# Kernel tuning notes

Hardware: AMD Instinct MI355X
Metric: run time of the kernel (lower is better)

The kernel has to match this reference:

```python
"""Hybrid bidirectional encoder block (Hymba-style parallel head groups).

One layer:  h = RMSNorm(x);  [q|k|v|u] = h @ W_in  (one combined input projection)
  head group A (half the mixing width, 8 heads x 64): 2-D neighbourhood attention over the
      token grid (row = t // 64, col = t % 64), window min(8, ROWS) x 16 clamped inside the grid,
      per-head QK RMS-norm, learned per-head relative-position bias over the 2-D offset.
  head group B (other half, 4 channel groups x 128): multi-scale centred mean pooling
      (windows 2/4/8/16, cumulative-sum form, border windows average valid positions only)
      minus the token, per-group linear map, learned per-channel scale.
  x = x + concat(A, B) @ W_out;   x = x + SwiGLU(RMSNorm(x)).
Inputs: x (BATCH, SEQ, D_MODEL) float32 plus per-layer parameters stacked on a leading DEPTH axis.
Output: (BATCH, SEQ, D_MODEL).
"""
import jax, jax.numpy as jnp
from jax import lax

D_MODEL = 1024
BATCH = 16
SEQ = 4096
DEPTH = 1

GRID_W = 64
NA_WIDTH = D_MODEL // 2
NA_HEADS = 8
NA_HEAD_DIM = NA_WIDTH // NA_HEADS
WIN_ROWS_MAX = 8
WIN_COLS = 16
POOL_WIDTH = D_MODEL - NA_WIDTH
POOL_WINDOWS = (2, 4, 8, 16)
POOL_GROUPS = len(POOL_WINDOWS)
POOL_GROUP_DIM = POOL_WIDTH // POOL_GROUPS
MIX_WIDTH = NA_WIDTH + POOL_WIDTH
IN_WIDTH = 3 * NA_WIDTH + POOL_WIDTH
D_FF = -(-8 * D_MODEL // (3 * 256)) * 256
EPS = 1e-6


def rms_norm(x, g):
    xf = x.astype(jnp.float32)
    y = xf * lax.rsqrt(jnp.mean(xf * xf, axis=-1, keepdims=True) + EPS)
    return (y * g.astype(jnp.float32)).astype(x.dtype)


def neighbourhood_attention(q, k, v, rpb):
    B, T, H, Dh = q.shape
    rows = T // GRID_W
    wr = min(WIN_ROWS_MAX, rows)
    q = q.reshape(B, rows, GRID_W, H, Dh)
    k = k.reshape(B, rows, GRID_W, H, Dh)
    v = v.reshape(B, rows, GRID_W, H, Dh)
    row_start = jnp.clip(jnp.arange(rows) - wr // 2, 0, rows - wr)
    cols = jnp.arange(GRID_W)
    col_idx = jnp.clip(cols - WIN_COLS // 2, 0, GRID_W - WIN_COLS)[:, None] + jnp.arange(WIN_COLS)
    col_rel = col_idx - cols[:, None] + (WIN_COLS - 1)
    rpb_cols = rpb.astype(jnp.float32)[:, :, col_rel]
    scale = Dh ** -0.5

    def one_row(r):
        rs = row_start[r]
        kb = lax.dynamic_slice_in_dim(k, rs, wr, axis=1)
        vb = lax.dynamic_slice_in_dim(v, rs, wr, axis=1)
        kg = kb[:, :, col_idx]
        vg = vb[:, :, col_idx]
        qr = lax.dynamic_index_in_dim(q, r, axis=1, keepdims=False)
        row_rel = rs + jnp.arange(wr) - r + (WIN_ROWS_MAX - 1)
        bias = jnp.transpose(rpb_cols[:, row_rel], (0, 2, 1, 3))
        s = jnp.einsum('bqhd,bwqkhd->bhqwk', qr, kg,
                       preferred_element_type=jnp.float32) * scale + bias[None]
        p = jax.nn.softmax(s.reshape(B, H, GRID_W, wr * WIN_COLS), axis=-1)
        p = p.reshape(B, H, GRID_W, wr, WIN_COLS).astype(v.dtype)
        return jnp.einsum('bhqwk,bwqkhd->bqhd', p, vg)

    out = lax.map(one_row, jnp.arange(rows))
    return jnp.moveaxis(out, 0, 1).reshape(B, T, H * Dh)


def multiscale_pool(u, w_pool, pool_scale):
    B, T, C = u.shape
    uf = u.astype(jnp.float32)
    csum = jnp.concatenate([jnp.zeros((B, 1, C), jnp.float32), jnp.cumsum(uf, axis=1)], axis=1)
    t = jnp.arange(T)
    outs = []
    for g, w in enumerate(POOL_WINDOWS):
        sl = slice(g * POOL_GROUP_DIM, (g + 1) * POOL_GROUP_DIM)
        lo = jnp.clip(t - w // 2, 0, T)
        hi = jnp.clip(t + w // 2, 0, T)
        cg = csum[:, :, sl]
        mean = (cg[:, hi] - cg[:, lo]) / (hi - lo).astype(jnp.float32)[:, None]
        outs.append(mean - uf[:, :, sl])
    d = jnp.stack(outs, axis=2).astype(u.dtype)
    y = jnp.einsum('btgc,gcd->btgd', d, w_pool).reshape(B, T, C)
    return y * pool_scale


def setup_inputs(seed: int = 0) -> dict:
    key = jax.random.key(seed)
    ks = jax.random.split(key, 14)
    f32 = jnp.float32
    nrm = lambda k, shape, fan_in: jax.random.normal(k, shape, f32) * fan_in ** -0.5
    gain = lambda k, shape: 1.0 + 0.02 * jax.random.normal(k, shape, f32)
    return {
        "x": jax.random.normal(ks[0], (BATCH, SEQ, D_MODEL), f32),
        "norm1_g": gain(ks[1], (DEPTH, D_MODEL)),
        "w_in": nrm(ks[2], (DEPTH, D_MODEL, IN_WIDTH), D_MODEL),
        "q_norm_g": gain(ks[3], (DEPTH, NA_HEAD_DIM)),
        "k_norm_g": gain(ks[4], (DEPTH, NA_HEAD_DIM)),
        "rpb": 0.1 * jax.random.normal(ks[5], (DEPTH, NA_HEADS, 2 * WIN_ROWS_MAX - 1, 2 * WIN_COLS - 1), f32),
        "w_pool": nrm(ks[6], (DEPTH, POOL_GROUPS, POOL_GROUP_DIM, POOL_GROUP_DIM), POOL_GROUP_DIM),
        "pool_scale": gain(ks[7], (DEPTH, POOL_WIDTH)),
        "w_out": nrm(ks[8], (DEPTH, MIX_WIDTH, D_MODEL), MIX_WIDTH),
        "norm2_g": gain(ks[9], (DEPTH, D_MODEL)),
        "w_gate": nrm(ks[10], (DEPTH, D_MODEL, D_FF), D_MODEL),
        "w_up": nrm(ks[11], (DEPTH, D_MODEL, D_FF), D_MODEL),
        "w_down": nrm(ks[12], (DEPTH, D_FF, D_MODEL), D_FF),
    }


def reference(x, norm1_g, w_in, q_norm_g, k_norm_g, rpb, w_pool, pool_scale, w_out,
              norm2_g, w_gate, w_up, w_down):
    B, T, _ = x.shape
    for l in range(DEPTH):
        h = rms_norm(x, norm1_g[l])
        proj = h @ w_in[l]
        q = proj[..., :NA_WIDTH].reshape(B, T, NA_HEADS, NA_HEAD_DIM)
        k = proj[..., NA_WIDTH:2 * NA_WIDTH].reshape(B, T, NA_HEADS, NA_HEAD_DIM)
        v = proj[..., 2 * NA_WIDTH:3 * NA_WIDTH].reshape(B, T, NA_HEADS, NA_HEAD_DIM)
        u = proj[..., 3 * NA_WIDTH:]
        q = rms_norm(q, q_norm_g[l])
        k = rms_norm(k, k_norm_g[l])
        a = neighbourhood_attention(q, k, v, rpb[l])
        p = multiscale_pool(u, w_pool[l], pool_scale[l])
        x = x + jnp.concatenate([a, p], axis=-1) @ w_out[l]
        h2 = rms_norm(x, norm2_g[l])
        x = x + (jax.nn.silu(h2 @ w_gate[l]) * (h2 @ w_up[l])) @ w_down[l]
    return x
```

## Files before the change

### kernel.hip

```cpp
#include <hip/hip_runtime.h>
#include <cstdio>
#include <cstdint>

#define LAS __attribute__((address_space(3)))
#define GAS __attribute__((address_space(1)))
typedef unsigned short bf16_t;
typedef short bf16x8 __attribute__((ext_vector_type(8)));
typedef short s16x4 __attribute__((ext_vector_type(4)));
typedef float f32x4 __attribute__((ext_vector_type(4)));
typedef float f32x2 __attribute__((ext_vector_type(2)));
typedef unsigned u32x4 __attribute__((ext_vector_type(4)));
typedef unsigned u32x2 __attribute__((ext_vector_type(2)));
constexpr int KMIX = 768;
typedef int i32x4 __attribute__((ext_vector_type(4)));
typedef int i32x8 __attribute__((ext_vector_type(8)));

constexpr int BATCH = 16, SEQ = 4096, D = 1024, M = BATCH * SEQ;
constexpr int NA = 512, NHEAD = 8, HD = 64, NIN = 2048, FF = 2816, NGU = 2 * FF;
constexpr float EPS = 1e-6f;
constexpr float LOG2E = 1.4426950408889634f;

__host__ __device__ __forceinline__ size_t tl_off(int row, int k, int K) { return ((((size_t)(row >> 4) * (size_t)(K >> 5)) + (size_t)(k >> 5)) << 9) + (size_t)((row & 15) * 32 + (k & 31)); }

__device__ __forceinline__ unsigned cvt_pk_bf16(float lo, float hi) { unsigned r; asm volatile("v_cvt_pk_bf16_f32 %0, %1, %2" : "=v"(r) : "v"(lo), "v"(hi)); return r; }

namespace pg8 {
constexpr int BM = 256, BK = 64, HALF = 128, HTB = HALF * BK * 2, STAGE_BYTES = 8 * HTB, NXCD = 8, WGM = 8;

__host__ __device__ __forceinline__ int lds_byte(int r, int c) { const int st = (r >> 4) * 2 + (c >> 5), rr = r & 15, cc = c & 31, ob = rr * 64 + cc * 2; return st * 1024 + (ob ^ (((ob >> 9) & 1) << 5)); }
__host__ __device__ __forceinline__ void stage_rc(int b, int& R, int& C) { const int st = b / 1024, sb = b % 1024, swz = sb ^ (((sb >> 9) & 1) << 5); R = (st >> 1) * 16 + swz / 64; C = (st & 1) * 32 + (swz % 64) / 2; }
__host__ __device__ __forceinline__ int perm32(int rho) { const int n = rho >> 4, i = rho & 15; return 8 * (i >> 2) + 4 * n + (i & 3); }

struct Unit { int pm, pn; };
struct Gemm { const bf16_t* A; const bf16_t* Bt; int M, N, K; unsigned sw8 = 0x7f7f7f7fu, sa8 = 0x7f7f7f7fu; };

struct StaticOrder {
    int nM, nN, nwg, G, c, wgm;
    __host__ __device__ void init(int M_, int N_, int G_, int c_, int wgm_ = WGM) { nM = M_ / BM; nN = N_ / BM; nwg = nM * nN; G = G_; c = c_; wgm = wgm_; }
    __host__ __device__ bool next(int i, Unit& u) const {
        const long L = (long)i * G + c; if (L >= nwg) return false;
        int wgid = (int)L; { const int q = nwg / NXCD, r = nwg % NXCD, xcd = wgid % NXCD, off = wgid / NXCD; wgid = (xcd < r ? xcd * (q + 1) : r * (q + 1) + (xcd - r) * q) + off; }
        const int nig = wgm * nN, gid = wgid / nig, fm = gid * wgm, gsz = (nM - fm) < wgm ? (nM - fm) : wgm;
        u.pm = fm + ((wgid % nig) % gsz); u.pn = (wgid % nig) / gsz; return true;
    }
    __device__ __forceinline__ void a_ready(const Unit&) const {}
    __device__ __forceinline__ void done(const Unit&) const {}
};

struct RevOrder : StaticOrder {
    __host__ __device__ bool next(int i, Unit& u) const { const bool ok = StaticOrder::next(i, u); if (ok) u.pm = nM - 1 - u.pm; return ok; }
};


struct EpiIn {
    static constexpr bool PERM = true, AFTER_DRAIN = false, LOADS_FIRST = false;
    bf16_t* QKVZ; const LAS float* gl; int pn0;
    __device__ __forceinline__ void operator()(const f32x4 (&acc)[2][2][4][2], const Unit& u, int wr, int wc, int fr, int fq) const {
        const int pn = u.pn + pn0, kind = pn >> 1;
        const int row0 = u.pm * BM + wr * 64 + fr;
        const int head = 4 * (pn & 1) + wc; const size_t rstride = kind < 3 ? HD : NA;
        bf16_t* base = QKVZ + (size_t)kind * ((size_t)M * NA) + 8 * fq
                     + (kind < 3 ? ((size_t)((row0 >> 12) * NHEAD + head) * SEQ + (row0 & (SEQ - 1))) * HD : (size_t)row0 * NA + head * HD);
        if (kind < 2) {
            const LAS float* g = gl + 64 * kind + 8 * fq;
            f32x4 gv[2][2];
#pragma unroll
            for (int bj = 0; bj < 2; ++bj)
#pragma unroll
                for (int n = 0; n < 2; ++n) gv[bj][n] = *(const LAS f32x4*)(g + 32 * bj + 4 * n);
            float ss[8];
#pragma unroll
            for (int i = 0; i < 8; ++i) { const int ai = i >> 2, m = i & 3; float a = 0.f;
#pragma unroll
                for (int bj = 0; bj < 2; ++bj)
#pragma unroll
                    for (int n = 0; n < 2; ++n) { const f32x4 v = acc[ai][bj][m][n]; a += (v[0] * v[0] + v[1] * v[1]) + (v[2] * v[2] + v[3] * v[3]); }
                ss[i] = a; }
#pragma unroll
            for (int i = 0; i < 8; ++i) ss[i] += __shfl_xor(ss[i], 16);
#pragma unroll
            for (int i = 0; i < 8; ++i) ss[i] += __shfl_xor(ss[i], 32);
#pragma unroll
            for (int i = 0; i < 8; ++i) { const int ai = i >> 2, m = i & 3;
                bf16_t* rowp = base + (size_t)(ai * HALF + m * 16) * rstride;
                const float r = __builtin_amdgcn_rsqf(ss[i] * (1.0f / 64.0f) + EPS);
#pragma unroll
                for (int bj = 0; bj < 2; ++bj) {
                    const f32x4 v0 = acc[ai][bj][m][0] * r * gv[bj][0], v1 = acc[ai][bj][m][1] * r * gv[bj][1];
                    u32x4 w; w.x = cvt_pk_bf16(v0[0], v0[1]); w.y = cvt_pk_bf16(v0[2], v0[3]); w.z = cvt_pk_bf16(v1[0], v1[1]); w.w = cvt_pk_bf16(v1[2], v1[3]);
                    *(u32x4*)(rowp + bj * 32) = w; }
            }
        } else {
#pragma unroll
            for (int ai = 0; ai < 2; ++ai)
#pragma unroll
                for (int m = 0; m < 4; ++m) {
                    bf16_t* rowp = base + (size_t)(ai * HALF + m * 16) * rstride;
#pragma unroll
                    for (int bj = 0; bj < 2; ++bj) {
                        const f32x4 v0 = acc[ai][bj][m][0], v1 = acc[ai][bj][m][1];
                        u32x4 w; w.x = cvt_pk_bf16(v0[0], v0[1]); w.y = cvt_pk_bf16(v0[2], v0[3]); w.z = cvt_pk_bf16(v1[0], v1[1]); w.w = cvt_pk_bf16(v1[2], v1[3]);
                        *(u32x4*)(rowp + bj * 32) = w; }
                }
        }
    }
};

struct EpiOut {
    static constexpr bool PERM = true, AFTER_DRAIN = false, LOADS_FIRST = true;
    const bf16_t* XN; const float* rrow; const float* g1; bf16_t* XB; float* ss;
    __device__ __forceinline__ void operator()(const f32x4 (&acc)[2][2][4][2], const Unit& u, int wr, int wc, int fr, int fq) const {
        const int row0 = u.pm * BM + wr * 64 + fr, col0 = u.pn * BM + wc * 32 + 8 * fq;
        const size_t off0 = (size_t)row0 * D + col0;
        const bf16_t* __restrict__ xp = XN + tl_off(row0, col0, D); bf16_t* __restrict__ bp = XB + tl_off(row0, col0, D);
        f32x4 gi[2][2];
#pragma unroll
        for (int bj = 0; bj < 2; ++bj)
#pragma unroll
            for (int n = 0; n < 2; ++n) { const f32x4 gv = *(const f32x4*)(g1 + col0 + bj * HALF + 4 * n);
                gi[bj][n] = (f32x4){__builtin_amdgcn_rcpf(gv[0]), __builtin_amdgcn_rcpf(gv[1]), __builtin_amdgcn_rcpf(gv[2]), __builtin_amdgcn_rcpf(gv[3])}; }
        u32x4 xa[8][2]; float rr[8], part[8];
#pragma unroll
        for (int i = 0; i < 8; ++i) rr[i] = rrow[row0 + (i >> 2) * HALF + (i & 3) * 16];
#define EO_LOAD(i) do { const size_t o_ = (size_t)((((i) >> 2) * 8 + ((i) & 3)) * (D / 32)) * 512; xa[i][0] = *(const u32x4*)(xp + o_); xa[i][1] = *(const u32x4*)(xp + o_ + 4 * 512); } while (0)
        EO_LOAD(0); EO_LOAD(1); EO_LOAD(2); EO_LOAD(3);
        asm volatile("" ::: "memory");
#pragma unroll
        for (int i = 0; i < 8; ++i) { const int ai = i >> 2, m = i & 3; const size_t o_ = (size_t)(ai * HALF + m * 16) * D; float p = 0.f;
#pragma unroll
            for (int bj = 0; bj < 2; ++bj) { const u32x4 w_ = xa[i][bj];
                const f32x4 x0 = {__builtin_bit_cast(float, w_.x << 16), __builtin_bit_cast(float, w_.x & 0xffff0000u), __builtin_bit_cast(float, w_.y << 16), __builtin_bit_cast(float, w_.y & 0xffff0000u)};
                const f32x4 x1 = {__builtin_bit_cast(float, w_.z << 16), __builtin_bit_cast(float, w_.z & 0xffff0000u), __builtin_bit_cast(float, w_.w << 16), __builtin_bit_cast(float, w_.w & 0xffff0000u)};
                const f32x4 v0 = acc[ai][bj][m][0] + x0 * (gi[bj][0] * rr[i]), v1 = acc[ai][bj][m][1] + x1 * (gi[bj][1] * rr[i]);
                u32x4 w; w.x = cvt_pk_bf16(v0[0], v0[1]); w.y = cvt_pk_bf16(v0[2], v0[3]); w.z = cvt_pk_bf16(v1[0], v1[1]); w.w = cvt_pk_bf16(v1[2], v1[3]);
                *(u32x4*)(bp + (size_t)((ai * 8 + m) * (D / 32) + 4 * bj) * 512) = w;
                p += (v0[0] * v0[0] + v0[1] * v0[1]) + (v0[2] * v0[2] + v0[3] * v0[3]) + (v1[0] * v1[0] + v1[1] * v1[1]) + (v1[2] * v1[2] + v1[3] * v1[3]); }
            part[i] = p;
            if (i + 4 < 8) { EO_LOAD((i + 4) & 7); }
            asm volatile("" ::: "memory"); }
#undef EO_LOAD
#pragma unroll
        for (int i = 0; i < 8; ++i) part[i] += __shfl_xor(part[i], 16);
#pragma unroll
        for (int i = 0; i < 8; ++i) part[i] += __shfl_xor(part[i], 32);
        if (fq == 0) {
#pragma unroll
            for (int i = 0; i < 8; ++i) atomicAdd(ss + row0 + (i >> 2) * HALF + (i & 3) * 16, part[i]);
        }
    }
};

struct EpiGU {
    static constexpr bool PERM = true, AFTER_DRAIN = false, LOADS_FIRST = true;
    bf16_t* ACT; const float* ss;
    __device__ __forceinline__ void operator()(const f32x4 (&acc)[2][2][4][2], const Unit& u, int wr, int wc, int fr, int fq) const {
        const int row0 = u.pm * BM + wr * 64 + fr, col0 = u.pn * HALF + wc * 32 + 8 * fq;
        float sv[8];
#pragma unroll
        for (int i = 0; i < 8; ++i) sv[i] = ss[row0 + (i >> 2) * HALF + (i & 3) * 16];
        asm volatile("" ::: "memory");
#pragma unroll
        for (int i = 0; i < 8; ++i) { const int ai = i >> 2, m = i & 3;
            const float rstd = __builtin_amdgcn_rsqf(sv[i] * (1.0f / (float)D) + EPS), ne = -LOG2E * rstd, r2 = rstd * rstd;
            unsigned w[4];
#pragma unroll
            for (int n = 0; n < 2; ++n)
#pragma unroll
                for (int h = 0; h < 2; ++h) {
                    const f32x2 g = {acc[ai][0][m][n][2 * h], acc[ai][0][m][n][2 * h + 1]}, up = {acc[ai][1][m][n][2 * h], acc[ai][1][m][n][2 * h + 1]};
                    const f32x2 t = g * ne; f32x2 e; e.x = __builtin_amdgcn_exp2f(t.x); e.y = __builtin_amdgcn_exp2f(t.y);
                    const f32x2 d = e + 1.0f; f32x2 r; r.x = __builtin_amdgcn_rcpf(d.x); r.y = __builtin_amdgcn_rcpf(d.y);
                    const f32x2 a = (g * up) * (r * r2);
                    w[2 * n + h] = cvt_pk_bf16(a.x, a.y); }
            *(u32x4*)(ACT + tl_off(row0 + ai * HALF + m * 16, col0, FF)) = (u32x4){w[0], w[1], w[2], w[3]};
        }
    }
};

struct EpiDown {
    static constexpr bool PERM = true, AFTER_DRAIN = false, LOADS_FIRST = true;
    const bf16_t* XB; float* out;
    __device__ __forceinline__ void operator()(const f32x4 (&acc)[2][2][4][2], const Unit& u, int wr, int wc, int fr, int fq) const {
        const int row0 = u.pm * BM + wr * 64 + fr, col0 = u.pn * BM + wc * 32 + 8 * fq;
        const size_t off0 = (size_t)row0 * D + col0;
        const bf16_t* __restrict__ bp = XB + tl_off(row0, col0, D); float* __restrict__ op = out + off0;
        u32x4 xa[8][2];
#define ED_LOAD(i) do { const size_t o_ = (size_t)((((i) >> 2) * 8 + ((i) & 3)) * (D / 32)) * 512; xa[i][0] = *(const u32x4*)(bp + o_); xa[i][1] = *(const u32x4*)(bp + o_ + 4 * 512); } while (0)
        ED_LOAD(0); ED_LOAD(1); ED_LOAD(2); ED_LOAD(3);
        asm volatile("" ::: "memory");
#pragma unroll
        for (int i = 0; i < 8; ++i) { const int ai = i >> 2, m = i & 3; const size_t o_ = (size_t)(ai * HALF + m * 16) * D;
#pragma unroll
            for (int bj = 0; bj < 2; ++bj) { const u32x4 w = xa[i][bj];
                const f32x4 r0 = {__builtin_bit_cast(float, w.x << 16), __builtin_bit_cast(float, w.x & 0xffff0000u), __builtin_bit_cast(float, w.y << 16), __builtin_bit_cast(float, w.y & 0xffff0000u)};
                const f32x4 r1 = {__builtin_bit_cast(float, w.z << 16), __builtin_bit_cast(float, w.z & 0xffff0000u), __builtin_bit_cast(float, w.w << 16), __builtin_bit_cast(float, w.w & 0xffff0000u)};
                *(f32x4*)(op + o_ + bj * HALF) = acc[ai][bj][m][0] + r0; *(f32x4*)(op + o_ + bj * HALF + 4) = acc[ai][bj][m][1] + r1; }
            if (i + 4 < 8) { ED_LOAD((i + 4) & 7); }
            asm volatile("" ::: "memory"); }
#undef ED_LOAD
    }
};

constexpr int ALL8 = 1 << 20;
template <class Epi, class Sched, bool ALIGN_EPI = false, bool SP2 = false, bool A_TILED = true, int NT8 = 0>
__device__ __forceinline__ void gemm_phase(LAS unsigned char* lds, const Gemm g, const Sched& S, const Epi& E) {
    static_assert(SP2, "only the two-MMA-blocks-per-barrier schedule is kept");
    int tid_ = threadIdx.x; asm volatile("" : "+v"(tid_));
    const int tid = tid_, wid = __builtin_amdgcn_readfirstlane(tid >> 6), lane = tid & 63, wr = wid >> 2, wc = wid & 3, fr = lane & 15, fq = lane >> 4;
    const int K = g.K, nt = K / BK;
    unsigned voffA[2], voffB[2];
#pragma unroll
    for (int i = 0; i < 2; ++i) { int R, C; stage_rc(tid * 16 + i * 8192, R, C); const int Rb = Epi::PERM ? ((R & ~31) + perm32(R & 31)) : R;
        voffA[i] = A_TILED ? (unsigned)tl_off(R, C, K) * 2u : (unsigned)(R * K + C) * 2u; voffB[i] = (unsigned)tl_off(Rb, C, K) * 2u; }
    const size_t kstepA = A_TILED ? (size_t)2048 : (size_t)(BK * 2), kstepB = 2048;
    const size_t hstep = (size_t)HALF * K * 2;
    const size_t tstep = 2 * hstep;
    const unsigned ldsw = (unsigned)wid * 1024u;
    const int aoff = lds_byte(wr * 64 + fr, fq * 8), boff = lds_byte(wc * 32 + fr, fq * 8);
#define PG8_SA(b, h) (((b) * 2 + (h)) * HTB)
#define PG8_SB(b, h) ((4 + (b) * 2 + (h)) * HTB)
#define PG8_STAGE(bufoff, gbase, voff) do { _Pragma("unroll") for (int _i = 0; _i < 2; ++_i) \
        __builtin_amdgcn_global_load_lds((const unsigned*)((const char*)(gbase) + (voff)[_i]), (LAS unsigned*)(lds + (bufoff) + ldsw + _i * 8192), 16, 0, 0); } while (0)
#define PG8_LDA(dst, b, h) do { _Pragma("unroll") for (int m = 0; m < 4; ++m) _Pragma("unroll") for (int k = 0; k < 2; ++k) dst[m][k] = *(const LAS bf16x8*)(lds + PG8_SA(b, h) + aoff + m * 2048 + k * 1024); } while (0)
#define PG8_LDB(dst, b, h) do { _Pragma("unroll") for (int n = 0; n < 2; ++n) _Pragma("unroll") for (int k = 0; k < 2; ++k) dst[n][k] = *(const LAS bf16x8*)(lds + PG8_SB(b, h) + boff + n * 2048 + k * 1024); } while (0)
#define PG8_CAT8(lo, hi) __builtin_shufflevector(__builtin_bit_cast(i32x4, lo), __builtin_bit_cast(i32x4, hi), 0, 1, 2, 3, 4, 5, 6, 7)
#define PG8_MMA(F8, ai, bj, At, Bt) do { __builtin_amdgcn_s_setprio(1); \
        if constexpr (F8) { _Pragma("unroll") for (int m = 0; m < 4; ++m) _Pragma("unroll") for (int n = 0; n < 2; ++n) \
            asm volatile("v_mfma_scale_f32_16x16x128_f8f6f4 %0, %1, %2, %0, %3, %4 op_sel_hi:[0,0,0]" : "+v"(acc[ai][bj][m][n]) : "v"(PG8_CAT8(Bt[n][0], Bt[n][1])), "v"(PG8_CAT8(At[m][0], At[m][1])), "v"(sc8w), "v"(sc8a)); } \
        else { _Pragma("unroll") for (int m = 0; m < 4; ++m) _Pragma("unroll") for (int n = 0; n < 2; ++n) _Pragma("unroll") for (int k = 0; k < 2; ++k) \
            acc[ai][bj][m][n] = __builtin_amdgcn_mfma_f32_16x16x32_bf16(Bt[n][k], At[m][k], acc[ai][bj][m][n], 0, 0, 0); } \
        __builtin_amdgcn_s_setprio(0); } while (0)
#define PG8_WAIT_V(n) asm volatile("s_waitcnt vmcnt(" #n ")" ::: "memory")
#define PG8_WAIT_L(n) asm volatile("s_waitcnt lgkmcnt(" #n ")" ::: "memory")
#define PG8_BAR __builtin_amdgcn_s_barrier()
#define PG8_SCHED __builtin_amdgcn_sched_barrier(0)
    const unsigned sc8w = g.sw8, sc8a = g.sa8;
    Unit cur, nxt; int ui = 0;
    if (!S.next(0, cur)) return;
    f32x4 acc[2][2][4][2];
#pragma unroll
    for (int a = 0; a < 2; ++a)
#pragma unroll
        for (int b = 0; b < 2; ++b)
#pragma unroll
            for (int m = 0; m < 4; ++m)
#pragma unroll
                for (int n = 0; n < 2; ++n) acc[a][b][m][n] = (f32x4){0.f, 0.f, 0.f, 0.f};
    bf16x8 At[4][2], B0[2][2], B1[2][2];
    const char* cA = (const char*)g.A + (size_t)cur.pm * tstep; const char* cB = (const char*)g.Bt + (size_t)cur.pn * tstep;
    S.a_ready(cur);
    PG8_STAGE(PG8_SB(0, 0), cB, voffB); PG8_STAGE(PG8_SB(0, 1), cB + hstep, voffB); PG8_STAGE(PG8_SA(0, 0), cA, voffA); PG8_STAGE(PG8_SA(0, 1), cA + hstep, voffA);
    if (wr == 1) PG8_BAR;
    PG8_WAIT_V(2); PG8_BAR;
    PG8_STAGE(PG8_SB(1, 0), cB + kstepB, voffB); PG8_STAGE(PG8_SA(1, 0), cA + kstepA, voffA); PG8_STAGE(PG8_SB(1, 1), cB + hstep + kstepB, voffB);
    PG8_WAIT_V(6); PG8_BAR;
    for (;;) {
        const bool has_next = S.next(ui + 1, nxt);
        const char* nA = has_next ? (const char*)g.A + (size_t)nxt.pm * tstep : cA; const char* nB = has_next ? (const char*)g.Bt + (size_t)nxt.pn * tstep : cB;
#define PG8_ITER_X(F8, WV) { \
            const bool last = (t == nt - 2); \
            const char* a1 = cA + (size_t)(t + 1) * kstepA; \
            const char* a2 = last ? nA : cA + (size_t)(t + 2) * kstepA; const char* b2 = last ? nB : cB + (size_t)(t + 2) * kstepB; \
            const char* a3 = a2 + kstepA; const char* b3 = b2 + kstepB; \
            if (last && has_next) S.a_ready(nxt); \
            PG8_LDB(B0, 0, 0); PG8_LDB(B1, 0, 1); PG8_SCHED; PG8_LDA(At, 0, 0); PG8_STAGE(PG8_SA(1, 1), a1 + hstep, voffA); \
            WV; PG8_WAIT_L(0); PG8_BAR; PG8_MMA(F8, 0, 0, At, B0); PG8_MMA(F8, 0, 1, At, B1); PG8_BAR; PG8_SCHED; \
            PG8_LDA(At, 0, 1); PG8_STAGE(PG8_SB(0, 0), b2, voffB); PG8_STAGE(PG8_SB(0, 1), b2 + hstep, voffB); PG8_STAGE(PG8_SA(0, 0), a2, voffA); \
            WV; PG8_WAIT_L(0); PG8_BAR; PG8_MMA(F8, 1, 0, At, B0); PG8_MMA(F8, 1, 1, At, B1); PG8_BAR; PG8_SCHED; \
            PG8_LDB(B0, 1, 0); PG8_LDB(B1, 1, 1); PG8_SCHED; PG8_LDA(At, 1, 0); PG8_STAGE(PG8_SA(0, 1), a2 + hstep, voffA); \
            WV; PG8_WAIT_L(0); PG8_BAR; PG8_MMA(F8, 0, 0, At, B0); PG8_MMA(F8, 0, 1, At, B1); PG8_BAR; PG8_SCHED; \
            PG8_LDA(At, 1, 1); PG8_STAGE(PG8_SB(1, 0), b3, voffB); PG8_STAGE(PG8_SB(1, 1), b3 + hstep, voffB); PG8_STAGE(PG8_SA(1, 0), a3, voffA); \
            PG8_WAIT_V(8); PG8_WAIT_L(0); PG8_BAR; PG8_MMA(F8, 1, 0, At, B0); PG8_MMA(F8, 1, 1, At, B1); PG8_BAR; PG8_SCHED; }
#define PG8_ITER(F8) PG8_ITER_X(F8, PG8_WAIT_V(8))
#define PG8_ITER_FIRST(F8) PG8_ITER_X(F8, (void)0)
        int t = 0;
        const bool peel = Epi::LOADS_FIRST && (ui > 0);
        if constexpr (NT8 > 0) { const int nt8 = NT8 < nt ? NT8 : nt;
            if (peel) { PG8_ITER_FIRST(true) t = 2; }
            _Pragma("nounroll") for (; t < nt8; t += 2) PG8_ITER(true)
            if constexpr (NT8 < ALL8) asm volatile("s_nop 15\n\ts_nop 15" ::: "memory"); }
        if constexpr (NT8 < ALL8) {
            if constexpr (NT8 == 0) { if (peel) { PG8_ITER_FIRST(false) t = 2; } }
            _Pragma("nounroll") for (; t < nt; t += 2) PG8_ITER(false) }
        if constexpr (NT8 > 0) asm volatile("s_nop 15\n\ts_nop 15\n\ts_nop 15" ::: "memory");
        if constexpr (ALIGN_EPI) { if (wr == 0) PG8_BAR; }
        if constexpr (!Epi::AFTER_DRAIN) { int fr_ = fr, fq_ = fq; asm volatile("" : "+v"(fr_), "+v"(fq_));
            E(acc, cur, wr, wc, fr_, fq_); S.done(cur); }
        if (!has_next) break;
#pragma unroll
        for (int a = 0; a < 2; ++a)
#pragma unroll
            for (int b = 0; b < 2; ++b)
#pragma unroll
                for (int m = 0; m < 4; ++m)
#pragma unroll
                    for (int n = 0; n < 2; ++n) acc[a][b][m][n] = (f32x4){0.f, 0.f, 0.f, 0.f};
        cur = nxt; cA = nA; cB = nB; ++ui;
        if constexpr (ALIGN_EPI) { if (wr == 1) PG8_BAR; }
    }
    PG8_WAIT_V(0);
    if constexpr (!ALIGN_EPI) { if (wr == 0) PG8_BAR; }
    PG8_BAR;
#undef PG8_SA
#undef PG8_SB
#undef PG8_STAGE
#undef PG8_LDA
#undef PG8_LDB
#undef PG8_MMA
#undef PG8_ITER
#undef PG8_ITER_X
#undef PG8_ITER_FIRST
#undef PG8_CAT8
#undef PG8_WAIT_V
#undef PG8_WAIT_L
#undef PG8_BAR
#undef PG8_SCHED
}
}

constexpr int NWAVES = 8;
#ifndef MK_N_LAUNCHES
#define MK_N_LAUNCHES 1
#endif
constexpr int N_LAUNCHES = MK_N_LAUNCHES;
constexpr int PER_PHASE = 6;
#ifndef PG8_SP2
#define PG8_SP2 true
#endif

constexpr size_t MiB = 1u << 20;
constexpr size_t WS_CTL = 0, CTL_ZERO_BYTES = 1 * MiB;
constexpr size_t WS_WIN = 2 * MiB;
constexpr size_t WS_WOUT = 6 * MiB;
constexpr size_t WS_WGU = 8 * MiB;
constexpr size_t WS_WDN = 20 * MiB;
constexpr size_t WS_XN = 32 * MiB;
constexpr size_t WS_QKVZ = 160 * MiB;
constexpr size_t WS_ACT = 416 * MiB;
constexpr size_t WS_XB = 768 * MiB;
constexpr size_t WS_XN8 = 896 * MiB;
constexpr size_t WS_WIN8 = 960 * MiB;
constexpr size_t WS_END = 962 * MiB;
static_assert(WS_WGU + (size_t)NGU * D * 2 <= WS_WDN && WS_WDN + (size_t)D * FF * 2 <= WS_XN && WS_ACT + (size_t)M * FF * 2 <= WS_END, "d_ws map");
constexpr int CW_BAR = 4096;
constexpr int CW_SS = 65536;
static_assert((size_t)(CW_SS + 2 * M) * 4 <= CTL_ZERO_BYTES, "ss, rrow inside the control region");

constexpr int RING_OFF = 0, RING_BYTES = 131072;
constexpr int LDSCTL_OFF = 157696, MISC_OFF = LDSCTL_OFF + 320;
constexpr int LDS_GAIN_OFF = LDSCTL_OFF + 512;
constexpr int LDS_BYTES = 163840;

typedef GAS unsigned gu32;
#define RLX_AGENT __ATOMIC_RELAXED, __HIP_MEMORY_SCOPE_AGENT
#define LDS_WAIT() asm volatile("s_waitcnt lgkmcnt(0)" ::: "memory")
__device__ __forceinline__ unsigned f2bf(float f) { unsigned u = __builtin_bit_cast(unsigned, f); return (u + 0x7fffu + ((u >> 16) & 1u)) >> 16; }
__device__ __forceinline__ unsigned pk2(float lo, float hi) { return f2bf(lo) | (f2bf(hi) << 16); }
__device__ __forceinline__ float bflo(unsigned w) { return __builtin_bit_cast(float, w << 16); }
__device__ __forceinline__ float bfhi(unsigned w) { return __builtin_bit_cast(float, w & 0xffff0000u); }

#define XB_TMO      128
#define XB_XCNT(j)  (256  + 64 * (j))
#define XB_XSUB(j)  (1280 + 64 * (j))
#define XB_XGEN(j)  (2304 + 64 * (j))
#define XB_TOP      3328
#define XB_TOPGEN   3392
#define XCD_BAR_WORDS 3456
#define XB_SPIN_CAP (1u << 18)

__device__ __forceinline__ unsigned xb_ld(unsigned* p)              { return __hip_atomic_load(p, __ATOMIC_RELAXED, __HIP_MEMORY_SCOPE_AGENT); }
__device__ __forceinline__ unsigned xb_add(unsigned* p, unsigned v) { return __hip_atomic_fetch_add(p, v, __ATOMIC_RELAXED, __HIP_MEMORY_SCOPE_AGENT); }
__device__ __forceinline__ unsigned xb_xcc_id() { return (unsigned)__builtin_amdgcn_s_getreg((3 << 11) | 20) & 0xFu; }
#define XB_SPIN(cond, bar) do { unsigned _sp = 0; while (cond) { __builtin_amdgcn_s_sleep(1); \
    if ((++_sp & 255u) == 0u) { if (xb_ld(&(bar)[XB_TMO])) break; if (_sp > XB_SPIN_CAP) { atomicAdd(&(bar)[XB_TMO], 1u); break; } } } } while (0)

struct XcdBarrier { unsigned* bar; unsigned x; volatile LAS unsigned* st; };

__device__ __forceinline__ XcdBarrier xcd_barrier_post(unsigned* bar, volatile LAS unsigned* st) {
    XcdBarrier b; b.bar = bar; b.x = xb_xcc_id(); b.st = st;
    if (threadIdx.x == 0) (void)xb_add(&bar[XB_XCNT(b.x)], 1u);
    return b;
}
__device__ __forceinline__ void xcd_barrier_complete(unsigned* bar, unsigned x, unsigned& nloc, unsigned& nx) {
    const unsigned G = gridDim.x * gridDim.y * gridDim.z;
    unsigned sum, cnt, mine, sp = 0u;
    for (;;) {
        sum = 0u; cnt = 0u; mine = 0u;
#pragma unroll
        for (unsigned j = 0; j < 16; ++j) { const unsigned c = xb_ld(&bar[XB_XCNT(j)]); sum += c; cnt += (c > 0u) ? 1u : 0u; mine = (j == x) ? c : mine; }
        if (sum == G) break;
        __builtin_amdgcn_s_sleep(1);
        if ((++sp & 255u) == 0u) { if (xb_ld(&bar[XB_TMO])) break; if (sp > XB_SPIN_CAP) { atomicAdd(&bar[XB_TMO], 1u); break; } }
    }
    nloc = mine > 0u ? mine : 1u; nx = cnt > 0u ? cnt : 1u;
}
__device__ __forceinline__ void xcd_barrier(const XcdBarrier& b) {
    asm volatile("s_waitcnt vmcnt(0)" ::: "memory");
    __syncthreads();
    if (threadIdx.x == 0) {
        unsigned* bar = b.bar;
        __builtin_amdgcn_s_waitcnt(0);
        unsigned nloc = b.st[0], nx = b.st[1];
        if (nloc == 0u) { xcd_barrier_complete(bar, b.x, nloc, nx); b.st[0] = nloc; b.st[1] = nx; }
        const unsigned old = xb_add(&bar[XB_XSUB(b.x)], 1u);
        const unsigned gen = old / nloc;
        if (old + 1u == (gen + 1u) * nloc) {
            __builtin_amdgcn_fence(__ATOMIC_RELEASE, "agent");
            asm volatile("s_waitcnt vmcnt(0)" ::: "memory");
            const unsigned og = xb_add(&bar[XB_TOP], 1u);
            const unsigned tg = og / nx;
            if (og + 1u == (tg + 1u) * nx) xb_add(&bar[XB_TOPGEN], 1u);
            else XB_SPIN(xb_ld(&bar[XB_TOPGEN]) == tg, bar);
            __builtin_amdgcn_fence(__ATOMIC_ACQUIRE, "agent");
            xb_add(&bar[XB_XGEN(b.x)], 1u);
            asm volatile("s_waitcnt vmcnt(0)" ::: "memory");
        } else {
            XB_SPIN(xb_ld(&bar[XB_XGEN(b.x)]) == gen, bar);
            __builtin_amdgcn_fence(__ATOMIC_ACQUIRE, "agent");
            asm volatile("s_waitcnt vmcnt(0)" ::: "memory");
        }
    }
    __syncthreads();
}

struct Frame {
    LAS unsigned char* lds;
    volatile LAS unsigned* MISC;
    gu32* ctl;
    int tid, lane, wave;
    int vcu, G;
    const float *x, *g1, *w_in, *gq, *gk, *rpb, *w_pool, *pscale, *w_out, *g2, *w_gate, *w_up, *w_down;
    float* out;
    bf16_t *Win_t, *Wout_t, *Wgu_t, *Wdn_t;
    bf16_t *XN, *QKVZ, *XB, *ACT;
    unsigned char *XN8, *Win8;
    float* ss; float* rrow; bf16_t* MIX;
};

__device__ __forceinline__ float wave_sum(float v) {
#pragma unroll
    for (int o = 1; o < 64; o <<= 1) v += __shfl_xor(v, o);
    return v;
}

__device__ __forceinline__ void p0_tile_out(bf16_t* WT, int K, int drow0, int k0, LAS float* scr, int lane) {
    LDS_WAIT(); asm volatile("" ::: "memory");
    const int c = lane & 7;
#pragma unroll
    for (int j = 0; j < 4; ++j) { const int n = (lane >> 3) + 8 * j; const LAS float* s = scr + (8 * c) * 33 + n;
        u32x4 o; o.x = pk2(s[0 * 33], s[1 * 33]); o.y = pk2(s[2 * 33], s[3 * 33]); o.z = pk2(s[4 * 33], s[5 * 33]); o.w = pk2(s[6 * 33], s[7 * 33]);
        *(GAS u32x4*)(WT + tl_off(drow0 + n, k0 + 8 * c, K)) = o; }
    LDS_WAIT(); asm volatile("" ::: "memory");
}
__device__ __forceinline__ unsigned pk4_fp8(float a, float b, float c, float d) {
    unsigned w = 0; w = (unsigned)__builtin_amdgcn_cvt_pk_fp8_f32(a, b, (int)w, false); w = (unsigned)__builtin_amdgcn_cvt_pk_fp8_f32(c, d, (int)w, true); return w; }
__device__ __forceinline__ size_t tl8_off(int row, int k, int K) { return (size_t)tl_off(row, k >> 1, K >> 1) * 2 + (k & 1); }
__device__ __forceinline__ void p0_tile_out8(unsigned char* W8, int K, int drow0, int k0, LAS float* scr, int lane) {
    LDS_WAIT(); asm volatile("" ::: "memory");
    const int c = lane & 7;
#pragma unroll
    for (int j = 0; j < 4; ++j) { const int n = (lane >> 3) + 8 * j; const LAS float* s = scr + (8 * c) * 33 + n;
        u32x2 o; o.x = pk4_fp8(32.f * s[0 * 33], 32.f * s[1 * 33], 32.f * s[2 * 33], 32.f * s[3 * 33]); o.y = pk4_fp8(32.f * s[4 * 33], 32.f * s[5 * 33], 32.f * s[6 * 33], 32.f * s[7 * 33]);
        *(GAS u32x2*)(W8 + tl8_off(drow0 + n, k0 + 8 * c, K)) = o; }
    LDS_WAIT(); asm volatile("" ::: "memory");
}
__device__ __forceinline__ void p0_transpose_item(const float* W, int ldw, int K, int k0, int n0, const float* gkv, bf16_t* WT, int drow0, LAS float* scr, int lane) {
#pragma unroll
    for (int i = 0; i < 32; ++i) { const int kk = 2 * i + (lane >> 5); float v = W[(size_t)(k0 + kk) * ldw + n0 + (lane & 31)]; if (gkv) v *= gkv[k0 + kk]; scr[kk * 33 + (lane & 31)] = v; }
    p0_tile_out(WT, K, drow0, k0, scr, lane);
}
__device__ __forceinline__ void p0_fold_item(const float* w_in, const float* w_pool, const float* pscale, int k0, int n0z, bf16_t* WT, int drow0, int lane) {
    const int n = lane & 31, kh = lane >> 5, g = n0z >> 7, d = (n0z & 127) + n;
    float acc[4] = {0.f, 0.f, 0.f, 0.f};
    const float* wrow = w_in + (size_t)(k0 + 4 * kh) * NIN + 3 * NA + 128 * g;
    const float* wp = w_pool + (size_t)g * 128 * 128 + d;
#pragma unroll 8
    for (int c4 = 0; c4 < 32; ++c4) {
        const float p0 = wp[(4 * c4 + 0) * 128], p1 = wp[(4 * c4 + 1) * 128], p2 = wp[(4 * c4 + 2) * 128], p3 = wp[(4 * c4 + 3) * 128];
#pragma unroll
        for (int i = 0; i < 4; ++i) { const f32x4 w = *(const f32x4*)(wrow + (size_t)i * NIN + 4 * c4); acc[i] += (w[0] * p0 + w[1] * p1) + (w[2] * p2 + w[3] * p3); }
    }
    const float ps = pscale[n0z + n];
    float hi[4];
#pragma unroll
    for (int i = 0; i < 4; ++i) { acc[i] *= ps; hi[i] = __shfl(acc[i], (lane + 32) & 63); }
    if (lane < 32) { u32x4 o; o.x = pk2(acc[0], acc[1]); o.y = pk2(acc[2], acc[3]); o.z = pk2(hi[0], hi[1]); o.w = pk2(hi[2], hi[3]);
        *(GAS u32x4*)(WT + tl_off(drow0 + n, k0, D)) = o; }
}
__device__ __forceinline__ int win_drow(int n0) { const int pn = n0 >> 8, c = n0 & 255; return 256 * pn + 128 * ((c >> 5) & 1) + 32 * (c >> 6); }

template <int R> __device__ __forceinline__ void rms_rows(const float* x, const f32x4 (&gg)[4], bf16_t* XN, unsigned char* XN8, float* rrow, int m0, int lane) {
    f32x4 v[R][4]; float s[R];
#pragma unroll
    for (int r = 0; r < R; ++r) { const GAS f32x4* xr = (const GAS f32x4*)(x + (size_t)(m0 + r) * D) + lane;
#pragma unroll
        for (int j = 0; j < 4; ++j) v[r][j] = xr[64 * j]; }
#pragma unroll
    for (int r = 0; r < R; ++r) { float a = 0.f;
#pragma unroll
        for (int j = 0; j < 4; ++j) a += (v[r][j].x * v[r][j].x + v[r][j].y * v[r][j].y) + (v[r][j].z * v[r][j].z + v[r][j].w * v[r][j].w);
        s[r] = a; }
#pragma unroll
    for (int o = 1; o < 64; o <<= 1) {
#pragma unroll
        for (int r = 0; r < R; ++r) s[r] += __shfl_xor(s[r], o); }
#pragma unroll
    for (int r = 0; r < R; ++r) { const float ms = s[r] * (1.f / D) + EPS, rstd = __builtin_amdgcn_rsqf(ms);
        if (lane == 0) rrow[m0 + r] = ms * rstd;
        bf16_t* orow = XN + tl_off(m0 + r, 4 * lane, D);
#pragma unroll
        for (int j = 0; j < 4; ++j) *(GAS unsigned long long*)(orow + (size_t)j * 8 * 512) = (unsigned long long)pk2(v[r][j].x * rstd * gg[j].x, v[r][j].y * rstd * gg[j].y) | ((unsigned long long)pk2(v[r][j].z * rstd * gg[j].z, v[r][j].w * rstd * gg[j].w) << 32);
        unsigned char* orow8 = XN8 + tl8_off(m0 + r, 4 * lane, D);
#pragma unroll
        for (int j = 0; j < 4; ++j) *(GAS unsigned*)(orow8 + (size_t)j * 4 * 1024) = pk4_fp8(v[r][j].x * rstd * gg[j].x, v[r][j].y * rstd * gg[j].y, v[r][j].z * rstd * gg[j].z, v[r][j].w * rstd * gg[j].w); }
}

struct P0Item { const float* W; const float* gk; bf16_t* WT; unsigned char* W8; int ldw, K, k0, n0, drow0, ko; };
__device__ __forceinline__ void p0_prologue(Frame& F) {
    LAS float* scr = (LAS float*)(F.lds + RING_OFF + F.wave * 16384);
    const int gw = F.vcu * NWAVES + F.wave, NGW = F.G * NWAVES, lane = F.lane;
    constexpr int KB = D / 64;
    constexpr int I_QKV = KB * (3 * NA / 32), I_O = KB * (D / 32), I_G = KB * (FF / 32), I_DN = (FF / 64) * (D / 32);
    constexpr int NITEMS = I_QKV + I_O + 2 * I_G + I_DN;
    for (int it = gw; it < (D / 8) * (NA / 32); it += NGW) { const int nb = it & 15, kb = it >> 4; p0_fold_item(F.w_in, F.w_pool, F.pscale, 8 * kb, 32 * nb, F.Win_t, win_drow(3 * NA + 32 * nb), lane); }
    f32x4 gg[4];
#pragma unroll
    for (int j = 0; j < 4; ++j) gg[j] = *((const f32x4*)F.g1 + lane + 64 * j);
    const int RPW = (M + F.G - 1) / F.G, rbeg = F.vcu * RPW, rend = (rbeg + RPW) < M ? (rbeg + RPW) : M, nb8 = (rend - rbeg) / 8;
    volatile LAS unsigned* tick = F.MISC + 16;
    int it = gw; bool rows_left = true;
    while (it < NITEMS || rows_left) {
        const bool has_item = it < NITEMS; P0Item I{};
        if (has_item) {
            int r = it;
            if (r < I_QKV) { const int nb = r % (3 * NA / 32), kb = r / (3 * NA / 32); I = P0Item{F.w_in, nullptr, nullptr, F.Win8, NIN, D, 64 * kb, 32 * nb, win_drow(32 * nb), 64 * kb}; }
            else if ((r -= I_QKV) < I_O) { const int nb = r % (D / 32), kb = r / (D / 32); I = kb < 8 ? P0Item{F.w_out, nullptr, nullptr, (unsigned char*)F.Wout_t, D, 2 * KMIX, 64 * kb, 32 * nb, 32 * nb, 64 * kb}
                                                                                                   : P0Item{F.w_out, nullptr, F.Wout_t, nullptr, D, KMIX, 64 * kb, 32 * nb, 32 * nb, 64 * kb - 256}; }
            else if ((r -= I_O) < 2 * I_G) { const int up = r >= I_G; if (up) r -= I_G; const int nb = r % (FF / 32), kb = r / (FF / 32), n0 = 32 * nb;
                I = P0Item{up ? F.w_up : F.w_gate, F.g2, F.Wgu_t, nullptr, FF, D, 64 * kb, n0, 256 * (n0 >> 7) + (n0 & 127) + 128 * up, 64 * kb}; }
            else { r -= 2 * I_G; const int nb = r % (D / 32), kb = r / (D / 32); I = P0Item{F.w_down, nullptr, F.Wdn_t, nullptr, D, FF, 64 * kb, 32 * nb, 32 * nb, 64 * kb}; }
        }
        float wv[32];
        if (has_item) {
#pragma unroll
            for (int i = 0; i < 32; ++i) { const int kk = 2 * i + (lane >> 5); wv[i] = I.W[(size_t)(I.k0 + kk) * I.ldw + I.n0 + (lane & 31)]; }
        }
        int m0 = 0;
        if (rows_left) { unsigned t = 0; if (lane == 0) t = __hip_atomic_fetch_add((LAS unsigned*)tick, 1u, __ATOMIC_RELAXED, __HIP_MEMORY_SCOPE_WORKGROUP);
            t = __builtin_amdgcn_readfirstlane(t); rows_left = (int)t < nb8; m0 = rbeg + 8 * (int)t; }
        f32x4 v[8][4];
        if (rows_left) {
#pragma unroll
            for (int r = 0; r < 8; ++r) { const GAS f32x4* xr = (const GAS f32x4*)(F.x + (size_t)(m0 + r) * D) + lane;
#pragma unroll
                for (int j = 0; j < 4; ++j) v[r][j] = xr[64 * j]; }
        }
        if (has_item) {
            if (I.gk) {
#pragma unroll
                for (int i = 0; i < 32; ++i) wv[i] *= I.gk[I.k0 + 2 * i + (lane >> 5)];
            }
#pragma unroll
            for (int i = 0; i < 32; ++i) scr[(2 * i + (lane >> 5)) * 33 + (lane & 31)] = wv[i];
            if (I.W8) p0_tile_out8(I.W8, I.K, I.drow0, I.ko, scr, lane); else p0_tile_out(I.WT, I.K, I.drow0, I.ko, scr, lane);
        }
        if (rows_left) {
            float s[8];
#pragma unroll
            for (int r = 0; r < 8; ++r) { float a = 0.f;
#pragma unroll
                for (int j = 0; j < 4; ++j) a += (v[r][j].x * v[r][j].x + v[r][j].y * v[r][j].y) + (v[r][j].z * v[r][j].z + v[r][j].w * v[r][j].w);
                s[r] = a; }
#pragma unroll
            for (int o = 1; o < 64; o <<= 1) {
#pragma unroll
                for (int r = 0; r < 8; ++r) s[r] += __shfl_xor(s[r], o); }
#pragma unroll
            for (int r = 0; r < 8; ++r) { const float ms = s[r] * (1.f / D) + EPS, rstd = __builtin_amdgcn_rsqf(ms);
                if (lane == 0) F.rrow[m0 + r] = ms * rstd;
                bf16_t* orow = F.XN + tl_off(m0 + r, 4 * lane, D);
#pragma unroll
                for (int j = 0; j < 4; ++j) *(GAS unsigned long long*)(orow + (size_t)j * 8 * 512) = (unsigned long long)pk2(v[r][j].x * rstd * gg[j].x, v[r][j].y * rstd * gg[j].y) | ((unsigned long long)pk2(v[r][j].z * rstd * gg[j].z, v[r][j].w * rstd * gg[j].w) << 32);
                unsigned char* orow8 = F.XN8 + tl8_off(m0 + r, 4 * lane, D);
#pragma unroll
                for (int j = 0; j < 4; ++j) *(GAS unsigned*)(orow8 + (size_t)j * 4 * 1024) = pk4_fp8(v[r][j].x * rstd * gg[j].x, v[r][j].y * rstd * gg[j].y, v[r][j].z * rstd * gg[j].z, v[r][j].w * rstd * gg[j].w); }
        }
        it += NGW;
    }
    if (F.wave == 0) for (int m = rbeg + 8 * nb8; m < rend; ++m) rms_rows<1>(F.x, gg, F.XN, F.XN8, F.rrow, m, lane);
}

constexpr int AT_IMG = 15 * 40 * 128;
constexpr int AT_A = 0;
constexpr int AT_B = AT_IMG;
constexpr int AT_TAB = 2 * AT_IMG;
static_assert(AT_TAB + 15 * 64 * 4 <= LDSCTL_OFF, "attention LDS map");
__device__ __forceinline__ int rs_of(int r) { int v = r - 4; v = v < 0 ? 0 : v; return v > 56 ? 56 : v; }

struct AttnUnit { int b, h, jh, r0, krow_lo, nrows; };
__device__ __forceinline__ AttnUnit attn_decode(int un) {
    AttnUnit u; const int bh = un >> 4, rc = (un >> 1) & 7; u.jh = un & 1; u.b = bh >> 3; u.h = bh & 7;
    u.r0 = 8 * rc; u.krow_lo = rs_of(u.r0); u.nrows = rs_of(u.r0 + 7) + 8 - u.krow_lo;
    return u;
}
__device__ __forceinline__ void glds16(const void* gsrc, unsigned lds_dst) { unsigned keep;
    asm volatile("s_mov_b32 %0, m0\n\ts_mov_b32 m0, %2\n\ts_nop 0\n\tglobal_load_lds_dwordx4 %1, off\n\ts_mov_b32 m0, %0" : "=&s"(keep) : "v"(gsrc), "s"(lds_dst) : "memory"); }
#define ATT_WAIT_BAR() do { asm volatile("s_waitcnt vmcnt(0) lgkmcnt(0)" ::: "memory"); __builtin_amdgcn_s_barrier(); asm volatile("" ::: "memory"); } while (0)
template <int KIND> __device__ __forceinline__ void attn_dma(unsigned dst, const bf16_t* src, const AttnUnit& u, int wid, int lane) {
    const int np = u.nrows * 5;
    const char* base = (const char*)(src + ((size_t)(u.b * NHEAD + u.h) * SEQ + u.krow_lo * 64 + 24 * u.jh) * HD);
#pragma unroll
    for (int it = 0; it < 10; ++it) {
        const int pi = it * 8 + wid;
        if (pi < np) {
            const int w = (pi * 205) >> 10, p = pi - 5 * w, c = 8 * p + (lane >> 3);
            const int sw = (KIND == 0) ? (((c >> 1) & 1) | (((c >> 3) & 3) << 1)) : ((((c >> 1) & 1) << 1) | (((c >> 3) & 1) << 2));
            const int ch = (lane & 7) ^ sw;
            const char* gp = base + (w * 64 + c) * (HD * 2) + ch * 16;
            glds16(gp, (unsigned)__builtin_amdgcn_readfirstlane(dst + pi * 1024));
        }
    }
}

__device__ __forceinline__ void p2_attention(Frame& F, const bf16_t* Qg, const bf16_t* Kg, const bf16_t* Vg, bf16_t* MIX) {
    const int lane = F.lane, wid = F.wave;
    LAS unsigned char* lds = F.lds;
    const unsigned lds0 = (unsigned)(size_t)F.lds;
    const int q = lane & 15, g = lane >> 4;
    constexpr int NUNITS = BATCH * NHEAD * 16, UW = 8;
    for (int uidx = F.vcu * UW; uidx < NUNITS; uidx += F.G * UW) {
        const int h = (uidx >> 4) & 7;
        __syncthreads();
        {   LAS float* tab = (LAS float*)(lds + AT_TAB);
            for (int i = F.tid; i < 15 * 64; i += NWAVES * 64) { const int rr = i >> 6, cc = (i & 63) - 16; tab[i] = (cc >= 0 && cc < 31) ? F.rpb[h * 465 + rr * 31 + cc] * LOG2E : 0.f; } }
        AttnUnit u = attn_decode(uidx);
        attn_dma<0>(lds0 + AT_A, Kg, u, wid, lane);
        bf16x8 qf[2][2];
#pragma unroll
        for (int jb = 0; jb < 2; ++jb) { const bf16_t* qp = Qg + ((size_t)(u.b * NHEAD + u.h) * SEQ + (u.r0 + wid) * 64 + 32 * u.jh + 16 * jb + q) * HD + 8 * g; qf[jb][0] = *(const bf16x8*)qp; qf[jb][1] = *(const bf16x8*)(qp + 32); }
        ATT_WAIT_BAR();
        for (int ui = 0; ui < UW; ++ui) {
            asm volatile("" : "+v"(qf[0][0]), "+v"(qf[0][1]), "+v"(qf[1][0]), "+v"(qf[1][1]));
            attn_dma<1>(lds0 + AT_B, Vg, u, wid, lane);
            const int r = u.r0 + wid, rs = rs_of(r), wbase = rs - u.krow_lo;
            u32x4 pw[2][8]; float il[2];
#pragma unroll
            for (int jb = 0; jb < 2; ++jb) {
                const int o = 8 * jb, kcol0 = 24 * u.jh + o, cq = 32 * u.jh + 16 * jb + q;
                int cs = cq - 8; cs = cs < 0 ? 0 : cs; cs = cs > 48 ? 48 : cs;
                f32x4 sc[8][2];
                {
                    const int fk = ((q >> 1) & 1) | (((jb + (q >> 2)) & 3) << 1), x0 = g ^ fk;
                    const LAS unsigned char* ka = lds + AT_A + (wbase * 40 + o + 8 * (q >> 2) + (q & 3)) * 128;
                    const LAS unsigned char* k0p = ka + x0 * 16;
                    const LAS unsigned char* k1p = ka + (x0 ^ 4) * 16;
#pragma unroll
                    for (int wl = 0; wl < 8; ++wl)
#pragma unroll
                        for (int blk = 0; blk < 2; ++blk) {
                            const bf16x8 k0 = *(const LAS bf16x8*)(k0p + wl * 5120 + blk * 512), k1 = *(const LAS bf16x8*)(k1p + wl * 5120 + blk * 512);
                            f32x4 a = (f32x4){0.f, 0.f, 0.f, 0.f};
                            a = __builtin_amdgcn_mfma_f32_16x16x32_bf16(k0, qf[jb][0], a, 0, 0, 0);
                            a = __builtin_amdgcn_mfma_f32_16x16x32_bf16(k1, qf[jb][1], a, 0, 0, 0);
                            sc[wl][blk] = a;
                        }
                }
                const LAS float* tab = (const LAS float*)(lds + AT_TAB) + (rs - r + 7) * 64 + 16 + (kcol0 - cq + 15) + 8 * g;
                const int voff = kcol0 + 8 * g - cs;
                float mx = -INFINITY;
#pragma unroll
                for (int wl = 0; wl < 8; ++wl)
#pragma unroll
                    for (int blk = 0; blk < 2; ++blk)
#pragma unroll
                        for (int e = 0; e < 4; ++e) {
                            const int ep = 4 * blk + e;
                            float s_ = sc[wl][blk][e] + tab[wl * 64 + ep];
                            s_ = ((unsigned)(voff + ep) < 16u) ? s_ : -INFINITY;
                            sc[wl][blk][e] = s_; mx = fmaxf(mx, s_);
                        }
                mx = fmaxf(mx, __shfl_xor(mx, 16)); mx = fmaxf(mx, __shfl_xor(mx, 32));
                float l = 0.f;
#pragma unroll
                for (int wl = 0; wl < 8; ++wl) {
                    float p[8];
#pragma unroll
                    for (int blk = 0; blk < 2; ++blk)
#pragma unroll
                        for (int e = 0; e < 4; ++e) { p[4 * blk + e] = __builtin_amdgcn_exp2f(sc[wl][blk][e] - mx); l += p[4 * blk + e]; }
                    pw[jb][wl].x = cvt_pk_bf16(p[0], p[1]); pw[jb][wl].y = cvt_pk_bf16(p[2], p[3]); pw[jb][wl].z = cvt_pk_bf16(p[4], p[5]); pw[jb][wl].w = cvt_pk_bf16(p[6], p[7]);
                }
                l += __shfl_xor(l, 16); l += __shfl_xor(l, 32);
                il[jb] = __builtin_amdgcn_rcpf(l);
            }
            ATT_WAIT_BAR();
            AttnUnit un = u; bf16x8 nq[2][2];
#pragma unroll
            for (int jb = 0; jb < 2; ++jb) { nq[jb][0] = qf[jb][0]; nq[jb][1] = qf[jb][1]; }
            if (ui < UW - 1) {
                un = attn_decode(uidx + ui + 1);
                attn_dma<0>(lds0 + AT_A, Kg, un, wid, lane);
#pragma unroll
                for (int jb = 0; jb < 2; ++jb) { const bf16_t* qp = Qg + ((size_t)(un.b * NHEAD + un.h) * SEQ + (un.r0 + wid) * 64 + 32 * un.jh + 16 * jb + q) * HD + 8 * g; nq[jb][0] = *(const bf16x8*)qp; nq[jb][1] = *(const bf16x8*)(qp + 32); }
            }
#pragma unroll
            for (int jb = 0; jb < 2; ++jb) {
                const int o = 8 * jb, cq = 32 * u.jh + 16 * jb + q;
                f32x4 ov[4];
#pragma unroll
                for (int n = 0; n < 4; ++n) ov[n] = (f32x4){0.f, 0.f, 0.f, 0.f};
                {
                    const int qr = q >> 2, p = lane & 3;
                    const int fv = (((qr >> 1) & 1) << 1) | (((jb + g) & 1) << 2);
                    const LAS unsigned char* vb = lds + AT_B + (wbase * 40 + o + 8 * g + qr) * 128 + (p >> 1) * 16 + (p & 1) * 8;
                    const LAS unsigned char* vn[4];
#pragma unroll
                    for (int n = 0; n < 4; ++n) vn[n] = vb + ((2 * n) ^ fv) * 16;
#pragma unroll
                    for (int wl = 0; wl < 8; ++wl) {
                        const bf16x8 pf = __builtin_bit_cast(bf16x8, pw[jb][wl]);
#pragma unroll
                        for (int n = 0; n < 4; ++n) {
                            const s16x4 lo = __builtin_bit_cast(s16x4, __builtin_amdgcn_ds_read_tr16_b64_v4i16((LAS s16x4*)(vn[n] + wl * 5120)));
                            const s16x4 hi = __builtin_bit_cast(s16x4, __builtin_amdgcn_ds_read_tr16_b64_v4i16((LAS s16x4*)(vn[n] + wl * 5120 + 512)));
                            const bf16x8 vf = (bf16x8){lo[0], lo[1], lo[2], lo[3], hi[0], hi[1], hi[2], hi[3]};
                            ov[n] = __builtin_amdgcn_mfma_f32_16x16x32_bf16(vf, pf, ov[n], 0, 0, 0);
                        }
                    }
                }
                unsigned char* op = (unsigned char*)MIX + (size_t)tl_off(u.b * SEQ + r * 64 + cq, 32 * u.h, KMIX) * 2 + 4 * g;
                const float il8 = 8.f * il[jb];
#pragma unroll
                for (int n = 0; n < 4; ++n) *(unsigned*)(op + 16 * n) = pk4_fp8(ov[n][0] * il8, ov[n][1] * il8, ov[n][2] * il8, ov[n][3] * il8);
            }
            ATT_WAIT_BAR();
            u = un;
#pragma unroll
            for (int jb = 0; jb < 2; ++jb) { qf[jb][0] = nq[jb][0]; qf[jb][1] = nq[jb][1]; }
        }
    }
}

__device__ __forceinline__ void up8(const u32x4 w, float (&v)[8]) {
    v[0] = bflo(w.x); v[1] = bfhi(w.x); v[2] = bflo(w.y); v[3] = bfhi(w.y); v[4] = bflo(w.z); v[5] = bfhi(w.z); v[6] = bflo(w.w); v[7] = bfhi(w.w);
}
__device__ __forceinline__ void pool_run(const bf16_t* __restrict__ Zg, bf16_t* __restrict__ MIX, int gw, int lane) {
    const int tb = 32 * gw, b = tb >> 12, t0 = tb & (SEQ - 1);
    const int half = 1 << (lane >> 4);
    const bf16_t* zb = Zg + (size_t)(b * SEQ) * NA + 8 * lane;
    bf16_t* ob = MIX + tl_off(b * SEQ, 256 + 8 * lane, KMIX);
    float S[8];
#pragma unroll
    for (int e = 0; e < 8; ++e) S[e] = 0.f;
    {   u32x4 w[16];
#pragma unroll
        for (int d = 0; d < 16; ++d) { int i = t0 + d - 8; i = i < 0 ? 0 : i; i = i > SEQ - 1 ? SEQ - 1 : i; w[d] = *(const u32x4*)(zb + (size_t)i * NA); }
#pragma unroll
        for (int d = 0; d < 16; ++d) { const int dd = d - 8, i = t0 + dd; const float mk = (dd >= -half && dd < half && i >= 0 && i < SEQ) ? 1.f : 0.f; float v[8]; up8(w[d], v);
#pragma unroll
            for (int e = 0; e < 8; ++e) S[e] += mk * v[e]; } }
    for (int c = 0; c < 4; ++c) {
        u32x4 zt[8], za[8], zs[8];
#pragma unroll
        for (int k = 0; k < 8; ++k) { const int t = t0 + 8 * c + k; int ia = t + half, is = t - half; ia = ia > SEQ - 1 ? SEQ - 1 : ia; is = is < 0 ? 0 : is;
            zt[k] = *(const u32x4*)(zb + (size_t)t * NA); za[k] = *(const u32x4*)(zb + (size_t)ia * NA); zs[k] = *(const u32x4*)(zb + (size_t)is * NA); }
#pragma unroll
        for (int k = 0; k < 8; ++k) { const int t = t0 + 8 * c + k;
            const int lo = (t - half) < 0 ? 0 : (t - half), hi = (t + half) > SEQ ? SEQ : (t + half);
            const float inv = 1.0f / (float)(hi - lo);
            float v[8]; up8(zt[k], v);
            u32x4 w;
            w.x = cvt_pk_bf16(S[0] * inv - v[0], S[1] * inv - v[1]); w.y = cvt_pk_bf16(S[2] * inv - v[2], S[3] * inv - v[3]);
            w.z = cvt_pk_bf16(S[4] * inv - v[4], S[5] * inv - v[5]); w.w = cvt_pk_bf16(S[6] * inv - v[6], S[7] * inv - v[7]);
            *(u32x4*)(ob + (size_t)(t >> 4) * (KMIX / 32) * 512 + (t & 15) * 32) = w;
            const float ma = (t + half < SEQ) ? 1.f : 0.f, ms = (t - half >= 0) ? 1.f : 0.f;
            float a[8], s[8]; up8(za[k], a); up8(zs[k], s);
#pragma unroll
            for (int e = 0; e < 8; ++e) S[e] += ma * a[e] - ms * s[e]; }
    }
}

__device__ __forceinline__ void p2_mixer(Frame& F) {
    const bf16_t* Qg = F.QKVZ; const bf16_t* Kg = F.QKVZ + (size_t)M * NA; const bf16_t* Vg = F.QKVZ + 2 * (size_t)M * NA; const bf16_t* Zg = F.QKVZ + 3 * (size_t)M * NA;
    bf16_t* MIX = F.MIX;
    for (int gw = F.vcu * NWAVES + F.wave; gw < M / 32; gw += F.G * NWAVES) pool_run(Zg, MIX, gw, F.lane);
    p2_attention(F, Qg, Kg, Vg, MIX);
    __syncthreads();
}

struct Args { const float* in[13]; float* out; unsigned char* ws; int ph_lo, ph_hi, li, pad; };
__global__ void __launch_bounds__(NWAVES * 64, 2) fwd_megakernel(Args args) {
    extern __shared__ __attribute__((aligned(16))) unsigned char lds[];
    Frame F;
    F.lds = (LAS unsigned char*)lds;
    F.MISC = (volatile LAS unsigned*)(F.lds + MISC_OFF);
    F.tid = threadIdx.x; F.lane = F.tid & 63; F.wave = __builtin_amdgcn_readfirstlane(F.tid >> 6);
    F.G = gridDim.x; { const int bx = blockIdx.x; F.vcu = (F.G % 8 == 0) ? (bx % 8) * (F.G / 8) + bx / 8 : bx; }
    unsigned char* ws = args.ws;
    F.ctl = (gu32*)(ws + WS_CTL);
    F.x = args.in[0]; F.g1 = args.in[1]; F.w_in = args.in[2]; F.gq = args.in[3]; F.gk = args.in[4]; F.rpb = args.in[5]; F.w_pool = args.in[6];
    F.pscale = args.in[7]; F.w_out = args.in[8]; F.g2 = args.in[9]; F.w_gate = args.in[10]; F.w_up = args.in[11]; F.w_down = args.in[12]; F.out = args.out;
    F.Win_t = (bf16_t*)(ws + WS_WIN); F.Wout_t = (bf16_t*)(ws + WS_WOUT); F.Wgu_t = (bf16_t*)(ws + WS_WGU); F.Wdn_t = (bf16_t*)(ws + WS_WDN);
    F.XN8 = ws + WS_XN8; F.Win8 = ws + WS_WIN8;
    F.XN = (bf16_t*)(ws + WS_XN); F.QKVZ = (bf16_t*)(ws + WS_QKVZ); F.XB = (bf16_t*)(ws + WS_XB); F.ACT = (bf16_t*)(ws + WS_ACT);
    F.ss = (float*)(ws + WS_CTL) + CW_SS; F.rrow = (float*)(ws + WS_CTL) + CW_SS + M; F.MIX = (bf16_t*)(ws + WS_ACT);
    for (int u = F.tid; u < (LDS_BYTES - LDSCTL_OFF) / 4; u += NWAVES * 64) ((LAS unsigned*)(F.lds + LDSCTL_OFF))[u] = 0u;
    __syncthreads();
    XcdBarrier bar; bar.bar = (unsigned*)(F.ctl + CW_BAR); bar.x = 0; bar.st = nullptr;
    if (N_LAUNCHES != PER_PHASE) bar = xcd_barrier_post((unsigned*)(F.ctl + CW_BAR), F.MISC + 8);
#define GRID_BAR() do { if (N_LAUNCHES != PER_PHASE) xcd_barrier(bar); } while (0)
    const int lo = args.ph_lo, hi = args.ph_hi;
#define IN(k) (lo <= (k) && (k) < hi)
#define BOTH(k) (IN(k) && IN((k) + 1))

    if (IN(0)) { p0_prologue(F); if (BOTH(0)) GRID_BAR(); }

    if (IN(1)) {
        { LAS float* gl = (LAS float*)(F.lds + LDS_GAIN_OFF);
          if (F.tid < 64) gl[F.tid] = F.gq[F.tid] * (0.125f * LOG2E); else if (F.tid < 128) gl[F.tid] = F.gk[F.tid - 64];
          __syncthreads(); }
        {
            pg8::Gemm g{(const bf16_t*)F.XN8, (const bf16_t*)F.Win8, M, 3 * NA, D / 2, 0x7a7a7a7au, 0x7f7f7f7fu};
            pg8::StaticOrder S; S.init(M, 3 * NA, F.G, (int)blockIdx.x, 16);
            pg8::EpiIn E{F.QKVZ, (const LAS float*)(F.lds + LDS_GAIN_OFF), 0};
            pg8::gemm_phase<pg8::EpiIn, pg8::StaticOrder, true, PG8_SP2, true, pg8::ALL8>(F.lds + RING_OFF, g, S, E);
        }
        {
            pg8::Gemm g{F.XN, F.Win_t + tl_off(3 * NA, 0, D), M, NA, D}; pg8::StaticOrder S; S.init(M, NA, F.G, (int)blockIdx.x);
            pg8::EpiIn E{F.QKVZ, (const LAS float*)(F.lds + LDS_GAIN_OFF), 6};
            pg8::gemm_phase<pg8::EpiIn, pg8::StaticOrder, true, PG8_SP2>(F.lds + RING_OFF, g, S, E);
        }
        if (BOTH(1)) GRID_BAR();
    }

    if (IN(2)) { p2_mixer(F); if (BOTH(2)) GRID_BAR(); }

    if (IN(3)) {
        pg8::Gemm g{F.MIX, F.Wout_t, M, D, KMIX, 0x7a7a7a7au, 0x7c7c7c7cu};
        pg8::StaticOrder S; S.init(M, D, F.G, (int)blockIdx.x);
        pg8::EpiOut E{F.XN, F.rrow, F.g1, F.XB, F.ss};
        pg8::gemm_phase<pg8::EpiOut, pg8::StaticOrder, true, PG8_SP2, true, 4>(F.lds + RING_OFF, g, S, E);
        if (BOTH(3)) GRID_BAR();
    }

    if (IN(4)) {
        pg8::Gemm g{F.XB, F.Wgu_t, M, NGU, D}; pg8::RevOrder S; S.init(M, NGU, F.G, (int)blockIdx.x);
        pg8::EpiGU E{F.ACT, F.ss};
        pg8::gemm_phase<pg8::EpiGU, pg8::RevOrder, true, PG8_SP2>(F.lds + RING_OFF, g, S, E);
        if (BOTH(4)) GRID_BAR();
    }

    if (IN(5)) {
        pg8::Gemm g{F.ACT, F.Wdn_t, M, D, FF}; pg8::StaticOrder S; S.init(M, D, F.G, (int)blockIdx.x);
        pg8::EpiDown E{F.XB, F.out};
        pg8::gemm_phase<pg8::EpiDown, pg8::StaticOrder, true, PG8_SP2>(F.lds + RING_OFF, g, S, E);
    }
#undef IN
#undef BOTH
#undef GRID_BAR
}

extern "C" void kernel_launch(void* const* d_in, const int* in_sizes, int n_in, void* d_out, int out_size, void* d_ws, size_t ws_size, hipStream_t stream) {
    static int grid = 0;
    if (grid == 0) {
        if (n_in != 13 || in_sizes[0] != M * D || out_size != M * D || ws_size < WS_END) { fprintf(stderr, "kernel_launch: unexpected shapes (n_in %d, in0 %d, out %d, ws %zu); nothing launched\n", n_in, n_in > 0 ? in_sizes[0] : -1, out_size, ws_size); grid = -1; return; }
        int dev = 0, cus = 0, per_cu = 0;
        if (hipGetDevice(&dev) != hipSuccess || hipDeviceGetAttribute(&cus, hipDeviceAttributeMultiprocessorCount, dev) != hipSuccess) { fprintf(stderr, "kernel_launch: device query failed\n"); grid = -1; return; }
        if (hipFuncSetAttribute((const void*)fwd_megakernel, hipFuncAttributeMaxDynamicSharedMemorySize, LDS_BYTES) != hipSuccess) { fprintf(stderr, "kernel_launch: hipFuncSetAttribute failed\n"); grid = -1; return; }
        if (hipOccupancyMaxActiveBlocksPerMultiprocessor(&per_cu, (const void*)fwd_megakernel, NWAVES * 64, LDS_BYTES) != hipSuccess || per_cu < 1) {
            fprintf(stderr, "kernel_launch: occupancy query reports %d workgroups per CU; nothing launched\n", per_cu); (void)hipGetLastError(); grid = -1; return; }
        (void)hipGetLastError();
        grid = cus;
    }
    if (grid < 0) return;
    if (hipMemsetAsync((char*)d_ws + WS_CTL, 0, CTL_ZERO_BYTES, stream) != hipSuccess) { fprintf(stderr, "kernel_launch: hipMemsetAsync failed\n"); return; }
    Args a{};
    for (int i = 0; i < 13; ++i) a.in[i] = (const float*)d_in[i];
    a.out = (float*)d_out; a.ws = (unsigned char*)d_ws;
    for (int li = 0; li < N_LAUNCHES; ++li) {
        a.ph_lo = (N_LAUNCHES == PER_PHASE) ? li : 0; a.ph_hi = (N_LAUNCHES == PER_PHASE) ? li + 1 : PER_PHASE; a.li = li;
        hipLaunchKernelGGL(fwd_megakernel, dim3(grid), dim3(NWAVES * 64), LDS_BYTES, stream, a);
        const hipError_t le = hipPeekAtLastError();
        if (le != hipSuccess) { fprintf(stderr, "kernel_launch: launch %d failed: %s\n", li, hipGetErrorName(le)); break; }
    }
}
```

Before: 1.406 ms.

## Coalesce epilogue stores via DPP row-pair swaps, add nontemporal hints, zero-init MFMA

```diff
diff --git a/kernel.hip b/kernel.hip
--- a/kernel.hip
+++ b/kernel.hip
@@ -40,7 +40,7 @@
     __host__ __device__ bool next(int i, Unit& u) const {
         const long L = (long)i * G + c; if (L >= nwg) return false;
         int wgid = (int)L; { const int q = nwg / NXCD, r = nwg % NXCD, xcd = wgid % NXCD, off = wgid / NXCD; wgid = (xcd < r ? xcd * (q + 1) : r * (q + 1) + (xcd - r) * q) + off; }
-        const int nig = wgm * nN, gid = wgid / nig, fm = gid * wgm, gsz = (nM - fm) < wgm ? (nM - fm) : wgm;
+        const int nig = wgm * nN, gid = wgid / nig, fm = gid * wgm, gsz = (nM % wgm == 0) ? wgm : ((nM - fm) < wgm ? (nM - fm) : wgm);
         u.pm = fm + ((wgid % nig) % gsz); u.pn = (wgid % nig) / gsz; return true;
     }
     __device__ __forceinline__ void a_ready(const Unit&) const {}
@@ -52,8 +52,16 @@
 };
 
 
+__device__ __forceinline__ void store_rowpair_nt(bf16_t* pe, size_t rstride, bool lodd, const u32x4 w0, const u32x4 w1) {
+    const u32x4 t = lodd ? w0 : w1; u32x4 g;
+    { const unsigned t0 = t.x, t1 = t.y, t2 = t.z, t3 = t.w;
+      g.x = (unsigned)__builtin_amdgcn_mov_dpp((int)t0, 0xB1, 0xf, 0xf, true); g.y = (unsigned)__builtin_amdgcn_mov_dpp((int)t1, 0xB1, 0xf, 0xf, true);
+      g.z = (unsigned)__builtin_amdgcn_mov_dpp((int)t2, 0xB1, 0xf, 0xf, true); g.w = (unsigned)__builtin_amdgcn_mov_dpp((int)t3, 0xB1, 0xf, 0xf, true); }
+    const u32x4 s1 = lodd ? g : w0, s2 = lodd ? w1 : g;
+    __builtin_nontemporal_store(s1, (u32x4*)pe); __builtin_nontemporal_store(s2, (u32x4*)(pe + rstride));
+}
 struct EpiIn {
-    static constexpr bool PERM = true, AFTER_DRAIN = false, LOADS_FIRST = false;
+    static constexpr bool PERM = true, AFTER_DRAIN = false, PREFETCH = false;
     bf16_t* QKVZ; const LAS float* gl; int pn0;
     __device__ __forceinline__ void operator()(const f32x4 (&acc)[2][2][4][2], const Unit& u, int wr, int wc, int fr, int fq) const {
         const int pn = u.pn + pn0, kind = pn >> 1;
@@ -61,6 +69,7 @@
         const int head = 4 * (pn & 1) + wc; const size_t rstride = kind < 3 ? HD : NA;
         bf16_t* base = QKVZ + (size_t)kind * ((size_t)M * NA) + 8 * fq
                      + (kind < 3 ? ((size_t)((row0 >> 12) * NHEAD + head) * SEQ + (row0 & (SEQ - 1))) * HD : (size_t)row0 * NA + head * HD);
+        const bool lodd = fr & 1; bf16_t* base_e = base - (size_t)(fr & 1) * rstride + 32 * (fr & 1);
         if (kind < 2) {
             const LAS float* g = gl + 64 * kind + 8 * fq;
             f32x4 gv[2][2];
@@ -82,32 +91,32 @@
             for (int i = 0; i < 8; ++i) ss[i] += __shfl_xor(ss[i], 32);
 #pragma unroll
             for (int i = 0; i < 8; ++i) { const int ai = i >> 2, m = i & 3;
-                bf16_t* rowp = base + (size_t)(ai * HALF + m * 16) * rstride;
                 const float r = __builtin_amdgcn_rsqf(ss[i] * (1.0f / 64.0f) + EPS);
+                u32x4 w[2];
 #pragma unroll
                 for (int bj = 0; bj < 2; ++bj) {
                     const f32x4 v0 = acc[ai][bj][m][0] * r * gv[bj][0], v1 = acc[ai][bj][m][1] * r * gv[bj][1];
-                    u32x4 w; w.x = cvt_pk_bf16(v0[0], v0[1]); w.y = cvt_pk_bf16(v0[2], v0[3]); w.z = cvt_pk_bf16(v1[0], v1[1]); w.w = cvt_pk_bf16(v1[2], v1[3]);
-                    *(u32x4*)(rowp + bj * 32) = w; }
+                    w[bj].x = cvt_pk_bf16(v0[0], v0[1]); w[bj].y = cvt_pk_bf16(v0[2], v0[3]); w[bj].z = cvt_pk_bf16(v1[0], v1[1]); w[bj].w = cvt_pk_bf16(v1[2], v1[3]); }
+                store_rowpair_nt(base_e + (size_t)(ai * HALF + m * 16) * rstride, rstride, lodd, w[0], w[1]);
             }
         } else {
 #pragma unroll
             for (int ai = 0; ai < 2; ++ai)
 #pragma unroll
                 for (int m = 0; m < 4; ++m) {
-                    bf16_t* rowp = base + (size_t)(ai * HALF + m * 16) * rstride;
+                    u32x4 w[2];
 #pragma unroll
                     for (int bj = 0; bj < 2; ++bj) {
                         const f32x4 v0 = acc[ai][bj][m][0], v1 = acc[ai][bj][m][1];
-                        u32x4 w; w.x = cvt_pk_bf16(v0[0], v0[1]); w.y = cvt_pk_bf16(v0[2], v0[3]); w.z = cvt_pk_bf16(v1[0], v1[1]); w.w = cvt_pk_bf16(v1[2], v1[3]);
-                        *(u32x4*)(rowp + bj * 32) = w; }
+                        w[bj].x = cvt_pk_bf16(v0[0], v0[1]); w[bj].y = cvt_pk_bf16(v0[2], v0[3]); w[bj].z = cvt_pk_bf16(v1[0], v1[1]); w[bj].w = cvt_pk_bf16(v1[2], v1[3]); }
+                    store_rowpair_nt(base_e + (size_t)(ai * HALF + m * 16) * rstride, rstride, lodd, w[0], w[1]);
                 }
         }
     }
 };
 
 struct EpiOut {
-    static constexpr bool PERM = true, AFTER_DRAIN = false, LOADS_FIRST = true;
+    static constexpr bool PERM = true, AFTER_DRAIN = false, PREFETCH = false;
     const bf16_t* XN; const float* rrow; const float* g1; bf16_t* XB; float* ss;
     __device__ __forceinline__ void operator()(const f32x4 (&acc)[2][2][4][2], const Unit& u, int wr, int wc, int fr, int fq) const {
         const int row0 = u.pm * BM + wr * 64 + fr, col0 = u.pn * BM + wc * 32 + 8 * fq;
@@ -122,7 +131,7 @@
         u32x4 xa[8][2]; float rr[8], part[8];
 #pragma unroll
         for (int i = 0; i < 8; ++i) rr[i] = rrow[row0 + (i >> 2) * HALF + (i & 3) * 16];
-#define EO_LOAD(i) do { const size_t o_ = (size_t)((((i) >> 2) * 8 + ((i) & 3)) * (D / 32)) * 512; xa[i][0] = *(const u32x4*)(xp + o_); xa[i][1] = *(const u32x4*)(xp + o_ + 4 * 512); } while (0)
+#define EO_LOAD(i) do { const size_t o_ = (size_t)((((i) >> 2) * 8 + ((i) & 3)) * (D / 32)) * 512; xa[i][0] = __builtin_nontemporal_load((const u32x4*)(xp + o_)); xa[i][1] = __builtin_nontemporal_load((const u32x4*)(xp + o_ + 4 * 512)); } while (0)
         EO_LOAD(0); EO_LOAD(1); EO_LOAD(2); EO_LOAD(3);
         asm volatile("" ::: "memory");
 #pragma unroll
@@ -133,7 +142,7 @@
                 const f32x4 x1 = {__builtin_bit_cast(float, w_.z << 16), __builtin_bit_cast(float, w_.z & 0xffff0000u), __builtin_bit_cast(float, w_.w << 16), __builtin_bit_cast(float, w_.w & 0xffff0000u)};
                 const f32x4 v0 = acc[ai][bj][m][0] + x0 * (gi[bj][0] * rr[i]), v1 = acc[ai][bj][m][1] + x1 * (gi[bj][1] * rr[i]);
                 u32x4 w; w.x = cvt_pk_bf16(v0[0], v0[1]); w.y = cvt_pk_bf16(v0[2], v0[3]); w.z = cvt_pk_bf16(v1[0], v1[1]); w.w = cvt_pk_bf16(v1[2], v1[3]);
-                *(u32x4*)(bp + (size_t)((ai * 8 + m) * (D / 32) + 4 * bj) * 512) = w;
+                __builtin_nontemporal_store(w, (u32x4*)(bp + (size_t)((ai * 8 + m) * (D / 32) + 4 * bj) * 512));
                 p += (v0[0] * v0[0] + v0[1] * v0[1]) + (v0[2] * v0[2] + v0[3] * v0[3]) + (v1[0] * v1[0] + v1[1] * v1[1]) + (v1[2] * v1[2] + v1[3] * v1[3]); }
             part[i] = p;
             if (i + 4 < 8) { EO_LOAD((i + 4) & 7); }
@@ -151,13 +160,17 @@
 };
 
 struct EpiGU {
-    static constexpr bool PERM = true, AFTER_DRAIN = false, LOADS_FIRST = true;
-    bf16_t* ACT; const float* ss;
+    static constexpr bool PERM = true, AFTER_DRAIN = false, PREFETCH = true;
+    bf16_t* ACT; const float* ss; unsigned lds_ss; const LAS float* ssl;
+    __device__ __forceinline__ void prefetch(const Unit& u, int wid) const {
+        if (wid == 0) { const int l = (int)__builtin_amdgcn_mbcnt_hi(~0u, __builtin_amdgcn_mbcnt_lo(~0u, 0u)); const float* src = ss + u.pm * BM + 4 * l;
+            asm volatile("s_mov_b32 m0, %1\n\ts_nop 0\n\tglobal_load_lds_dwordx4 %0, off" :: "v"(src), "s"(lds_ss) : "memory"); }
+    }
     __device__ __forceinline__ void operator()(const f32x4 (&acc)[2][2][4][2], const Unit& u, int wr, int wc, int fr, int fq) const {
         const int row0 = u.pm * BM + wr * 64 + fr, col0 = u.pn * HALF + wc * 32 + 8 * fq;
         float sv[8];
 #pragma unroll
-        for (int i = 0; i < 8; ++i) sv[i] = ss[row0 + (i >> 2) * HALF + (i & 3) * 16];
+        for (int i = 0; i < 8; ++i) sv[i] = ssl[wr * 64 + fr + (i >> 2) * HALF + (i & 3) * 16];
         asm volatile("" ::: "memory");
 #pragma unroll
         for (int i = 0; i < 8; ++i) { const int ai = i >> 2, m = i & 3;
@@ -172,20 +185,20 @@
                     const f32x2 d = e + 1.0f; f32x2 r; r.x = __builtin_amdgcn_rcpf(d.x); r.y = __builtin_amdgcn_rcpf(d.y);
                     const f32x2 a = (g * up) * (r * r2);
                     w[2 * n + h] = cvt_pk_bf16(a.x, a.y); }
-            *(u32x4*)(ACT + tl_off(row0 + ai * HALF + m * 16, col0, FF)) = (u32x4){w[0], w[1], w[2], w[3]};
+            __builtin_nontemporal_store((u32x4){w[0], w[1], w[2], w[3]}, (u32x4*)(ACT + tl_off(row0 + ai * HALF + m * 16, col0, FF)));
         }
     }
 };
 
 struct EpiDown {
-    static constexpr bool PERM = true, AFTER_DRAIN = false, LOADS_FIRST = true;
+    static constexpr bool PERM = true, AFTER_DRAIN = false, PREFETCH = false;
     const bf16_t* XB; float* out;
     __device__ __forceinline__ void operator()(const f32x4 (&acc)[2][2][4][2], const Unit& u, int wr, int wc, int fr, int fq) const {
         const int row0 = u.pm * BM + wr * 64 + fr, col0 = u.pn * BM + wc * 32 + 8 * fq;
-        const size_t off0 = (size_t)row0 * D + col0;
-        const bf16_t* __restrict__ bp = XB + tl_off(row0, col0, D); float* __restrict__ op = out + off0;
+        const bf16_t* __restrict__ bp = XB + tl_off(row0, col0, D);
+        const bool lodd = fr & 1; float* __restrict__ ope = out + (size_t)(row0 - (fr & 1)) * D + col0 + 4 * (fr & 1);
         u32x4 xa[8][2];
-#define ED_LOAD(i) do { const size_t o_ = (size_t)((((i) >> 2) * 8 + ((i) & 3)) * (D / 32)) * 512; xa[i][0] = *(const u32x4*)(bp + o_); xa[i][1] = *(const u32x4*)(bp + o_ + 4 * 512); } while (0)
+#define ED_LOAD(i) do { const size_t o_ = (size_t)((((i) >> 2) * 8 + ((i) & 3)) * (D / 32)) * 512; xa[i][0] = __builtin_nontemporal_load((const u32x4*)(bp + o_)); xa[i][1] = __builtin_nontemporal_load((const u32x4*)(bp + o_ + 4 * 512)); } while (0)
         ED_LOAD(0); ED_LOAD(1); ED_LOAD(2); ED_LOAD(3);
         asm volatile("" ::: "memory");
 #pragma unroll
@@ -194,7 +207,11 @@
             for (int bj = 0; bj < 2; ++bj) { const u32x4 w = xa[i][bj];
                 const f32x4 r0 = {__builtin_bit_cast(float, w.x << 16), __builtin_bit_cast(float, w.x & 0xffff0000u), __builtin_bit_cast(float, w.y << 16), __builtin_bit_cast(float, w.y & 0xffff0000u)};
                 const f32x4 r1 = {__builtin_bit_cast(float, w.z << 16), __builtin_bit_cast(float, w.z & 0xffff0000u), __builtin_bit_cast(float, w.w << 16), __builtin_bit_cast(float, w.w & 0xffff0000u)};
-                *(f32x4*)(op + o_ + bj * HALF) = acc[ai][bj][m][0] + r0; *(f32x4*)(op + o_ + bj * HALF + 4) = acc[ai][bj][m][1] + r1; }
+                const f32x4 vA = acc[ai][bj][m][0] + r0, vB = acc[ai][bj][m][1] + r1, t = lodd ? vA : vB; f32x4 g;
+#pragma unroll
+                for (int e = 0; e < 4; ++e) { const float te = t[e]; g[e] = __builtin_bit_cast(float, __builtin_amdgcn_mov_dpp(__builtin_bit_cast(int, te), 0xB1, 0xf, 0xf, true)); }
+                const f32x4 s1 = lodd ? g : vA, s2 = lodd ? vB : g;
+                *(f32x4*)(ope + o_ + bj * HALF) = s1; *(f32x4*)(ope + D + o_ + bj * HALF) = s2; }
             if (i + 4 < 8) { ED_LOAD((i + 4) & 7); }
             asm volatile("" ::: "memory"); }
 #undef ED_LOAD
@@ -203,9 +220,9 @@
 
 constexpr int ALL8 = 1 << 20;
 template <class Epi, class Sched, bool ALIGN_EPI = false, bool SP2 = false, bool A_TILED = true, int NT8 = 0>
-__device__ __forceinline__ void gemm_phase(LAS unsigned char* lds, const Gemm g, const Sched& S, const Epi& E) {
+__device__ __forceinline__ void gemm_phase(LAS unsigned char* lds, const Gemm g, const Sched& S, const Epi& E, const int wave) {
     static_assert(SP2, "only the two-MMA-blocks-per-barrier schedule is kept");
-    int tid_ = threadIdx.x; asm volatile("" : "+v"(tid_));
+    int tid_ = wave * 64 + (int)__builtin_amdgcn_mbcnt_hi(~0u, __builtin_amdgcn_mbcnt_lo(~0u, 0u)); asm volatile("" : "+v"(tid_));
     const int tid = tid_, wid = __builtin_amdgcn_readfirstlane(tid >> 6), lane = tid & 63, wr = wid >> 2, wc = wid & 3, fr = lane & 15, fq = lane >> 4;
     const int K = g.K, nt = K / BK;
     unsigned voffA[2], voffB[2];
@@ -216,17 +233,24 @@
     const size_t hstep = (size_t)HALF * K * 2;
     const size_t tstep = 2 * hstep;
     const unsigned ldsw = (unsigned)wid * 1024u;
+    const unsigned ldsbase = (unsigned)(size_t)lds + ldsw;
     const int aoff = lds_byte(wr * 64 + fr, fq * 8), boff = lds_byte(wc * 32 + fr, fq * 8);
 #define PG8_SA(b, h) (((b) * 2 + (h)) * HTB)
 #define PG8_SB(b, h) ((4 + (b) * 2 + (h)) * HTB)
 #define PG8_STAGE(bufoff, gbase, voff) do { _Pragma("unroll") for (int _i = 0; _i < 2; ++_i) \
-        __builtin_amdgcn_global_load_lds((const unsigned*)((const char*)(gbase) + (voff)[_i]), (LAS unsigned*)(lds + (bufoff) + ldsw + _i * 8192), 16, 0, 0); } while (0)
+        asm volatile("s_mov_b32 m0, %2\n\ts_nop 0\n\tglobal_load_lds_dwordx4 %0, %1" :: "v"((voff)[_i]), "s"((const char*)(gbase)), "s"(ldsbase + (unsigned)((bufoff) + _i * 8192)) : "memory"); } while (0)
 #define PG8_LDA(dst, b, h) do { _Pragma("unroll") for (int m = 0; m < 4; ++m) _Pragma("unroll") for (int k = 0; k < 2; ++k) dst[m][k] = *(const LAS bf16x8*)(lds + PG8_SA(b, h) + aoff + m * 2048 + k * 1024); } while (0)
 #define PG8_LDB(dst, b, h) do { _Pragma("unroll") for (int n = 0; n < 2; ++n) _Pragma("unroll") for (int k = 0; k < 2; ++k) dst[n][k] = *(const LAS bf16x8*)(lds + PG8_SB(b, h) + boff + n * 2048 + k * 1024); } while (0)
 #define PG8_CAT8(lo, hi) __builtin_shufflevector(__builtin_bit_cast(i32x4, lo), __builtin_bit_cast(i32x4, hi), 0, 1, 2, 3, 4, 5, 6, 7)
-#define PG8_MMA(F8, ai, bj, At, Bt) do { __builtin_amdgcn_s_setprio(1); \
-        if constexpr (F8) { _Pragma("unroll") for (int m = 0; m < 4; ++m) _Pragma("unroll") for (int n = 0; n < 2; ++n) \
-            asm volatile("v_mfma_scale_f32_16x16x128_f8f6f4 %0, %1, %2, %0, %3, %4 op_sel_hi:[0,0,0]" : "+v"(acc[ai][bj][m][n]) : "v"(PG8_CAT8(Bt[n][0], Bt[n][1])), "v"(PG8_CAT8(At[m][0], At[m][1])), "v"(sc8w), "v"(sc8a)); } \
+#define PG8_MMA(F8, Z, ai, bj, At, Bt) do { __builtin_amdgcn_s_setprio(1); \
+        if constexpr (F8) { _Pragma("unroll") for (int m = 0; m < 4; ++m) _Pragma("unroll") for (int n = 0; n < 2; ++n) { \
+            if constexpr (Z) asm volatile("v_mfma_scale_f32_16x16x128_f8f6f4 %0, %1, %2, 0, %3, %4 op_sel_hi:[0,0,0]" : "=&v"(acc[ai][bj][m][n]) : "v"(PG8_CAT8(Bt[n][0], Bt[n][1])), "v"(PG8_CAT8(At[m][0], At[m][1])), "v"(sc8w), "v"(sc8a)); \
+            else asm volatile("v_mfma_scale_f32_16x16x128_f8f6f4 %0, %1, %2, %0, %3, %4 op_sel_hi:[0,0,0]" : "+v"(acc[ai][bj][m][n]) : "v"(PG8_CAT8(Bt[n][0], Bt[n][1])), "v"(PG8_CAT8(At[m][0], At[m][1])), "v"(sc8w), "v"(sc8a)); } } \
+        else if constexpr (Z) {     \
+            _Pragma("unroll") for (int m = 0; m < 4; ++m) _Pragma("unroll") for (int n = 0; n < 2; ++n) \
+                asm volatile("v_mfma_f32_16x16x32_bf16 %0, %1, %2, 0" : "=&v"(acc[ai][bj][m][n]) : "v"(Bt[n][0]), "v"(At[m][0])); \
+            _Pragma("unroll") for (int m = 0; m < 4; ++m) _Pragma("unroll") for (int n = 0; n < 2; ++n) \
+                asm volatile("v_mfma_f32_16x16x32_bf16 %0, %1, %2, %0" : "+v"(acc[ai][bj][m][n]) : "v"(Bt[n][1]), "v"(At[m][1])); } \
         else { _Pragma("unroll") for (int m = 0; m < 4; ++m) _Pragma("unroll") for (int n = 0; n < 2; ++n) _Pragma("unroll") for (int k = 0; k < 2; ++k) \
             acc[ai][bj][m][n] = __builtin_amdgcn_mfma_f32_16x16x32_bf16(Bt[n][k], At[m][k], acc[ai][bj][m][n], 0, 0, 0); } \
         __builtin_amdgcn_s_setprio(0); } while (0)
@@ -238,14 +262,6 @@
     Unit cur, nxt; int ui = 0;
     if (!S.next(0, cur)) return;
     f32x4 acc[2][2][4][2];
-#pragma unroll
-    for (int a = 0; a < 2; ++a)
-#pragma unroll
-        for (int b = 0; b < 2; ++b)
-#pragma unroll
-            for (int m = 0; m < 4; ++m)
-#pragma unroll
-                for (int n = 0; n < 2; ++n) acc[a][b][m][n] = (f32x4){0.f, 0.f, 0.f, 0.f};
     bf16x8 At[4][2], B0[2][2], B1[2][2];
     const char* cA = (const char*)g.A + (size_t)cur.pm * tstep; const char* cB = (const char*)g.Bt + (size_t)cur.pn * tstep;
     S.a_ready(cur);
@@ -257,44 +273,36 @@
     for (;;) {
         const bool has_next = S.next(ui + 1, nxt);
         const char* nA = has_next ? (const char*)g.A + (size_t)nxt.pm * tstep : cA; const char* nB = has_next ? (const char*)g.Bt + (size_t)nxt.pn * tstep : cB;
-#define PG8_ITER_X(F8, WV) { \
+#define PG8_ITER_X(F8, Z) { \
             const bool last = (t == nt - 2); \
             const char* a1 = cA + (size_t)(t + 1) * kstepA; \
             const char* a2 = last ? nA : cA + (size_t)(t + 2) * kstepA; const char* b2 = last ? nB : cB + (size_t)(t + 2) * kstepB; \
             const char* a3 = a2 + kstepA; const char* b3 = b2 + kstepB; \
             if (last && has_next) S.a_ready(nxt); \
+            if constexpr (Epi::PREFETCH) { if (last) E.prefetch(cur, wid); } \
             PG8_LDB(B0, 0, 0); PG8_LDB(B1, 0, 1); PG8_SCHED; PG8_LDA(At, 0, 0); PG8_STAGE(PG8_SA(1, 1), a1 + hstep, voffA); \
-            WV; PG8_WAIT_L(0); PG8_BAR; PG8_MMA(F8, 0, 0, At, B0); PG8_MMA(F8, 0, 1, At, B1); PG8_BAR; PG8_SCHED; \
+            PG8_WAIT_V(8); PG8_WAIT_L(0); PG8_BAR; PG8_MMA(F8, Z, 0, 0, At, B0); PG8_MMA(F8, Z, 0, 1, At, B1); PG8_BAR; PG8_SCHED; \
             PG8_LDA(At, 0, 1); PG8_STAGE(PG8_SB(0, 0), b2, voffB); PG8_STAGE(PG8_SB(0, 1), b2 + hstep, voffB); PG8_STAGE(PG8_SA(0, 0), a2, voffA); \
-            WV; PG8_WAIT_L(0); PG8_BAR; PG8_MMA(F8, 1, 0, At, B0); PG8_MMA(F8, 1, 1, At, B1); PG8_BAR; PG8_SCHED; \
+            PG8_WAIT_V(8); PG8_WAIT_L(0); PG8_BAR; PG8_MMA(F8, Z, 1, 0, At, B0); PG8_MMA(F8, Z, 1, 1, At, B1); PG8_BAR; PG8_SCHED; \
             PG8_LDB(B0, 1, 0); PG8_LDB(B1, 1, 1); PG8_SCHED; PG8_LDA(At, 1, 0); PG8_STAGE(PG8_SA(0, 1), a2 + hstep, voffA); \
-            WV; PG8_WAIT_L(0); PG8_BAR; PG8_MMA(F8, 0, 0, At, B0); PG8_MMA(F8, 0, 1, At, B1); PG8_BAR; PG8_SCHED; \
+            PG8_WAIT_V(8); PG8_WAIT_L(0); PG8_BAR; PG8_MMA(F8, false, 0, 0, At, B0); PG8_MMA(F8, false, 0, 1, At, B1); PG8_BAR; PG8_SCHED; \
             PG8_LDA(At, 1, 1); PG8_STAGE(PG8_SB(1, 0), b3, voffB); PG8_STAGE(PG8_SB(1, 1), b3 + hstep, voffB); PG8_STAGE(PG8_SA(1, 0), a3, voffA); \
-            PG8_WAIT_V(8); PG8_WAIT_L(0); PG8_BAR; PG8_MMA(F8, 1, 0, At, B0); PG8_MMA(F8, 1, 1, At, B1); PG8_BAR; PG8_SCHED; }
-#define PG8_ITER(F8) PG8_ITER_X(F8, PG8_WAIT_V(8))
-#define PG8_ITER_FIRST(F8) PG8_ITER_X(F8, (void)0)
+            PG8_WAIT_V(8); PG8_WAIT_L(0); PG8_BAR; PG8_MMA(F8, false, 1, 0, At, B0); PG8_MMA(F8, false, 1, 1, At, B1); PG8_BAR; PG8_SCHED; }
+#define PG8_ITER(F8) PG8_ITER_X(F8, false)
+#define PG8_ITER_FIRST(F8) PG8_ITER_X(F8, true)
         int t = 0;
-        const bool peel = Epi::LOADS_FIRST && (ui > 0);
         if constexpr (NT8 > 0) { const int nt8 = NT8 < nt ? NT8 : nt;
-            if (peel) { PG8_ITER_FIRST(true) t = 2; }
+            { PG8_ITER_FIRST(true) } t = 2;
             _Pragma("nounroll") for (; t < nt8; t += 2) PG8_ITER(true)
             if constexpr (NT8 < ALL8) asm volatile("s_nop 15\n\ts_nop 15" ::: "memory"); }
         if constexpr (NT8 < ALL8) {
-            if constexpr (NT8 == 0) { if (peel) { PG8_ITER_FIRST(false) t = 2; } }
+            if constexpr (NT8 == 0) { { PG8_ITER_FIRST(false) } t = 2; }
             _Pragma("nounroll") for (; t < nt; t += 2) PG8_ITER(false) }
         if constexpr (NT8 > 0) asm volatile("s_nop 15\n\ts_nop 15\n\ts_nop 15" ::: "memory");
         if constexpr (ALIGN_EPI) { if (wr == 0) PG8_BAR; }
         if constexpr (!Epi::AFTER_DRAIN) { int fr_ = fr, fq_ = fq; asm volatile("" : "+v"(fr_), "+v"(fq_));
             E(acc, cur, wr, wc, fr_, fq_); S.done(cur); }
         if (!has_next) break;
-#pragma unroll
-        for (int a = 0; a < 2; ++a)
-#pragma unroll
-            for (int b = 0; b < 2; ++b)
-#pragma unroll
-                for (int m = 0; m < 4; ++m)
-#pragma unroll
-                    for (int n = 0; n < 2; ++n) acc[a][b][m][n] = (f32x4){0.f, 0.f, 0.f, 0.f};
         cur = nxt; cA = nA; cB = nB; ++ui;
         if constexpr (ALIGN_EPI) { if (wr == 1) PG8_BAR; }
     }
@@ -489,6 +497,37 @@
 }
 __device__ __forceinline__ int win_drow(int n0) { const int pn = n0 >> 8, c = n0 & 255; return 256 * pn + 128 * ((c >> 5) & 1) + 32 * (c >> 6); }
 
+__device__ __forceinline__ void p0_fold_staged(Frame& F) {
+    const int tid = F.tid, lane = F.lane, wave = F.wave;
+    const int kb = F.vcu >> 1, g0 = 2 * (F.vcu & 1), k0 = 8 * kb;
+    LAS float* Lp = (LAS float*)(F.lds + RING_OFF);
+    LAS float* Lw = (LAS float*)(F.lds + RING_OFF + RING_BYTES);
+    const f32x4* gp = (const f32x4*)(F.w_pool + (size_t)g0 * 128 * 128);
+#pragma unroll
+    for (int i = 0; i < 16; ++i) ((LAS f32x4*)Lp)[tid + 512 * i] = gp[tid + 512 * i];
+#pragma unroll
+    for (int i = 0; i < 2; ++i) { const int ch = tid + 512 * i, row = ch >> 7, c4 = ch & 127; ((LAS f32x4*)Lw)[ch] = *(const f32x4*)(F.w_in + (size_t)(k0 + row) * NIN + 3 * NA + 4 * c4); }
+    __syncthreads();
+    {   const int nb = 8 * (F.vcu & 1) + wave, n0z = 32 * nb, g = nb >> 2, n = lane & 31, kh = lane >> 5, d = (n0z & 127) + n;
+        const LAS float* wp = Lp + (g - g0) * 128 * 128 + d;
+        const LAS float* wr = Lw + (4 * kh) * 512 + 128 * g;
+        float acc[4] = {0.f, 0.f, 0.f, 0.f};
+#pragma unroll 8
+        for (int c4 = 0; c4 < 32; ++c4) {
+            const float p0 = wp[(4 * c4 + 0) * 128], p1 = wp[(4 * c4 + 1) * 128], p2 = wp[(4 * c4 + 2) * 128], p3 = wp[(4 * c4 + 3) * 128];
+#pragma unroll
+            for (int i = 0; i < 4; ++i) { const f32x4 w = *(const LAS f32x4*)(wr + i * 512 + 4 * c4); acc[i] += (w[0] * p0 + w[1] * p1) + (w[2] * p2 + w[3] * p3); }
+        }
+        const float ps = F.pscale[n0z + n];
+        float hi[4];
+#pragma unroll
+        for (int i = 0; i < 4; ++i) { acc[i] *= ps; hi[i] = __shfl(acc[i], (lane + 32) & 63); }
+        if (lane < 32) { u32x4 o; o.x = pk2(acc[0], acc[1]); o.y = pk2(acc[2], acc[3]); o.z = pk2(hi[0], hi[1]); o.w = pk2(hi[2], hi[3]);
+            *(GAS u32x4*)(F.Win_t + tl_off(win_drow(3 * NA + 32 * nb) + n, k0, D)) = o; }
+    }
+    __syncthreads();
+}
+
 template <int R> __device__ __forceinline__ void rms_rows(const float* x, const f32x4 (&gg)[4], bf16_t* XN, unsigned char* XN8, float* rrow, int m0, int lane) {
     f32x4 v[R][4]; float s[R];
 #pragma unroll
@@ -522,10 +561,8 @@
     constexpr int KB = D / 64;
     constexpr int I_QKV = KB * (3 * NA / 32), I_O = KB * (D / 32), I_G = KB * (FF / 32), I_DN = (FF / 64) * (D / 32);
     constexpr int NITEMS = I_QKV + I_O + 2 * I_G + I_DN;
-    for (int it = gw; it < (D / 8) * (NA / 32); it += NGW) { const int nb = it & 15, kb = it >> 4; p0_fold_item(F.w_in, F.w_pool, F.pscale, 8 * kb, 32 * nb, F.Win_t, win_drow(3 * NA + 32 * nb), lane); }
-    f32x4 gg[4];
-#pragma unroll
-    for (int j = 0; j < 4; ++j) gg[j] = *((const f32x4*)F.g1 + lane + 64 * j);
+    if (F.G == 256) p0_fold_staged(F);
+    else for (int it = gw; it < (D / 8) * (NA / 32); it += NGW) { const int nb = it & 15, kb = it >> 4; p0_fold_item(F.w_in, F.w_pool, F.pscale, 8 * kb, 32 * nb, F.Win_t, win_drow(3 * NA + 32 * nb), lane); }
     const int RPW = (M + F.G - 1) / F.G, rbeg = F.vcu * RPW, rend = (rbeg + RPW) < M ? (rbeg + RPW) : M, nb8 = (rend - rbeg) / 8;
     volatile LAS unsigned* tick = F.MISC + 16;
     int it = gw; bool rows_left = true;
@@ -543,7 +580,7 @@
         float wv[32];
         if (has_item) {
 #pragma unroll
-            for (int i = 0; i < 32; ++i) { const int kk = 2 * i + (lane >> 5); wv[i] = I.W[(size_t)(I.k0 + kk) * I.ldw + I.n0 + (lane & 31)]; }
+            for (int i = 0; i < 32; ++i) { const int kk = 2 * i + (lane >> 5); wv[i] = __builtin_nontemporal_load(I.W + (size_t)(I.k0 + kk) * I.ldw + I.n0 + (lane & 31)); }
         }
         int m0 = 0;
         if (rows_left) { unsigned t = 0; if (lane == 0) t = __hip_atomic_fetch_add((LAS unsigned*)tick, 1u, __ATOMIC_RELAXED, __HIP_MEMORY_SCOPE_WORKGROUP);
@@ -553,7 +590,7 @@
 #pragma unroll
             for (int r = 0; r < 8; ++r) { const GAS f32x4* xr = (const GAS f32x4*)(F.x + (size_t)(m0 + r) * D) + lane;
 #pragma unroll
-                for (int j = 0; j < 4; ++j) v[r][j] = xr[64 * j]; }
+                for (int j = 0; j < 4; ++j) v[r][j] = __builtin_nontemporal_load(xr + 64 * j); }
         }
         if (has_item) {
             if (I.gk) {
@@ -575,19 +612,54 @@
             for (int o = 1; o < 64; o <<= 1) {
 #pragma unroll
                 for (int r = 0; r < 8; ++r) s[r] += __shfl_xor(s[r], o); }
-#pragma unroll
-            for (int r = 0; r < 8; ++r) { const float ms = s[r] * (1.f / D) + EPS, rstd = __builtin_amdgcn_rsqf(ms);
-                if (lane == 0) F.rrow[m0 + r] = ms * rstd;
-                bf16_t* orow = F.XN + tl_off(m0 + r, 4 * lane, D);
-#pragma unroll
-                for (int j = 0; j < 4; ++j) *(GAS unsigned long long*)(orow + (size_t)j * 8 * 512) = (unsigned long long)pk2(v[r][j].x * rstd * gg[j].x, v[r][j].y * rstd * gg[j].y) | ((unsigned long long)pk2(v[r][j].z * rstd * gg[j].z, v[r][j].w * rstd * gg[j].w) << 32);
-                unsigned char* orow8 = F.XN8 + tl8_off(m0 + r, 4 * lane, D);
-#pragma unroll
-                for (int j = 0; j < 4; ++j) *(GAS unsigned*)(orow8 + (size_t)j * 4 * 1024) = pk4_fp8(v[r][j].x * rstd * gg[j].x, v[r][j].y * rstd * gg[j].y, v[r][j].z * rstd * gg[j].z, v[r][j].w * rstd * gg[j].w); }
+            float rs8[8];
+#pragma unroll
+            for (int r = 0; r < 8; ++r) { const float ms = s[r] * (1.f / D) + EPS; rs8[r] = __builtin_amdgcn_rsqf(ms); if (lane == 0) F.rrow[m0 + r] = ms * rs8[r]; }
+            const bool lodd = lane & 1, lhi = lane & 2;
+            f32x4 gg[4];
+            { int l_ = lane; asm volatile("" : "+v"(l_));
+#pragma unroll
+              for (int j = 0; j < 4; ++j) gg[j] = *((const f32x4*)F.g1 + l_ + 64 * j); }
+#pragma unroll
+            for (int rq = 0; rq < 2; ++rq) {
+                unsigned q8[4][4];
+#pragma unroll
+                for (int rh = 0; rh < 2; ++rh) {
+                    const int r0 = 4 * rq + 2 * rh, r1 = r0 + 1;
+#pragma unroll
+                    for (int j = 0; j < 4; ++j) {
+                        const float x0 = v[r0][j].x * rs8[r0] * gg[j].x, x1 = v[r0][j].y * rs8[r0] * gg[j].y, x2 = v[r0][j].z * rs8[r0] * gg[j].z, x3 = v[r0][j].w * rs8[r0] * gg[j].w;
+                        const float y0 = v[r1][j].x * rs8[r1] * gg[j].x, y1 = v[r1][j].y * rs8[r1] * gg[j].y, y2 = v[r1][j].z * rs8[r1] * gg[j].z, y3 = v[r1][j].w * rs8[r1] * gg[j].w;
+                        const unsigned a0 = pk2(x0, x1), a1 = pk2(x2, x3), b0 = pk2(y0, y1), b1 = pk2(y2, y3);
+                        q8[2 * rh][j] = pk4_fp8(x0, x1, x2, x3); q8[2 * rh + 1][j] = pk4_fp8(y0, y1, y2, y3);
+                        const unsigned t0 = lodd ? a0 : b0, t1 = lodd ? a1 : b1;
+                        const unsigned g0 = (unsigned)__builtin_amdgcn_mov_dpp((int)t0, 0xB1, 0xf, 0xf, true), g1 = (unsigned)__builtin_amdgcn_mov_dpp((int)t1, 0xB1, 0xf, 0xf, true);
+                        u32x4 o; o.x = lodd ? g0 : a0; o.y = lodd ? g1 : a1; o.z = lodd ? b0 : g0; o.w = lodd ? b1 : g1;
+                        *(GAS u32x4*)(F.XN + tl_off(m0 + r0 + (lane & 1), 8 * (lane >> 1) + 256 * j, D)) = o;
+                        __builtin_amdgcn_sched_barrier(0);
+                    }
+                }
+#pragma unroll
+                for (int j = 0; j < 4; ++j) {
+                    const unsigned t0 = q8[0][j], t1 = q8[1][j], t2 = q8[2][j], t3 = q8[3][j];
+                    const unsigned sA = lodd ? t0 : t1, sB = lodd ? t2 : t3;
+                    const unsigned rA = (unsigned)__builtin_amdgcn_mov_dpp((int)sA, 0xB1, 0xf, 0xf, true), rB = (unsigned)__builtin_amdgcn_mov_dpp((int)sB, 0xB1, 0xf, 0xf, true);
+                    const unsigned u0 = lodd ? rA : t0, u1 = lodd ? t1 : rA;
+                    const unsigned w0 = lodd ? rB : t2, w1 = lodd ? t3 : rB;
+                    const unsigned c0 = lhi ? u0 : w0, c1 = lhi ? u1 : w1;
+                    const unsigned d0 = (unsigned)__builtin_amdgcn_mov_dpp((int)c0, 0x4E, 0xf, 0xf, true), d1 = (unsigned)__builtin_amdgcn_mov_dpp((int)c1, 0x4E, 0xf, 0xf, true);
+                    u32x4 o; o.x = lhi ? d0 : u0; o.y = lhi ? d1 : u1; o.z = lhi ? w0 : d0; o.w = lhi ? w1 : d1;
+                    *(GAS u32x4*)(F.XN8 + tl8_off(m0 + 4 * rq + (lane & 3), 16 * (lane >> 2) + 256 * j, D)) = o;
+                    __builtin_amdgcn_sched_barrier(0);
+                }
+            }
         }
         it += NGW;
     }
-    if (F.wave == 0) for (int m = rbeg + 8 * nb8; m < rend; ++m) rms_rows<1>(F.x, gg, F.XN, F.XN8, F.rrow, m, lane);
+    if (F.wave == 0 && rbeg + 8 * nb8 < rend) { f32x4 gt[4];
+#pragma unroll
+        for (int j = 0; j < 4; ++j) gt[j] = *((const f32x4*)F.g1 + lane + 64 * j);
+        for (int m = rbeg + 8 * nb8; m < rend; ++m) rms_rows<1>(F.x, gt, F.XN, F.XN8, F.rrow, m, lane); }
 }
 
 constexpr int AT_IMG = 15 * 40 * 128;
@@ -637,7 +709,7 @@
         attn_dma<0>(lds0 + AT_A, Kg, u, wid, lane);
         bf16x8 qf[2][2];
 #pragma unroll
-        for (int jb = 0; jb < 2; ++jb) { const bf16_t* qp = Qg + ((size_t)(u.b * NHEAD + u.h) * SEQ + (u.r0 + wid) * 64 + 32 * u.jh + 16 * jb + q) * HD + 8 * g; qf[jb][0] = *(const bf16x8*)qp; qf[jb][1] = *(const bf16x8*)(qp + 32); }
+        for (int jb = 0; jb < 2; ++jb) { const bf16_t* qp = Qg + ((size_t)(u.b * NHEAD + u.h) * SEQ + (u.r0 + wid) * 64 + 32 * u.jh + 16 * jb + q) * HD + 8 * g; qf[jb][0] = __builtin_nontemporal_load((const bf16x8*)qp); qf[jb][1] = __builtin_nontemporal_load((const bf16x8*)(qp + 32)); }
         ATT_WAIT_BAR();
         for (int ui = 0; ui < UW; ++ui) {
             asm volatile("" : "+v"(qf[0][0]), "+v"(qf[0][1]), "+v"(qf[1][0]), "+v"(qf[1][1]));
@@ -701,7 +773,7 @@
                 un = attn_decode(uidx + ui + 1);
                 attn_dma<0>(lds0 + AT_A, Kg, un, wid, lane);
 #pragma unroll
-                for (int jb = 0; jb < 2; ++jb) { const bf16_t* qp = Qg + ((size_t)(un.b * NHEAD + un.h) * SEQ + (un.r0 + wid) * 64 + 32 * un.jh + 16 * jb + q) * HD + 8 * g; nq[jb][0] = *(const bf16x8*)qp; nq[jb][1] = *(const bf16x8*)(qp + 32); }
+                for (int jb = 0; jb < 2; ++jb) { const bf16_t* qp = Qg + ((size_t)(un.b * NHEAD + un.h) * SEQ + (un.r0 + wid) * 64 + 32 * un.jh + 16 * jb + q) * HD + 8 * g; nq[jb][0] = __builtin_nontemporal_load((const bf16x8*)qp); nq[jb][1] = __builtin_nontemporal_load((const bf16x8*)(qp + 32)); }
             }
 #pragma unroll
             for (int jb = 0; jb < 2; ++jb) {
@@ -728,10 +800,12 @@
                         }
                     }
                 }
-                unsigned char* op = (unsigned char*)MIX + (size_t)tl_off(u.b * SEQ + r * 64 + cq, 32 * u.h, KMIX) * 2 + 4 * g;
+                unsigned char* op = (unsigned char*)MIX + (size_t)tl_off(u.b * SEQ + r * 64 + cq, 32 * u.h, KMIX) * 2 + 16 * g;
                 const float il8 = 8.f * il[jb];
-#pragma unroll
-                for (int n = 0; n < 4; ++n) *(unsigned*)(op + 16 * n) = pk4_fp8(ov[n][0] * il8, ov[n][1] * il8, ov[n][2] * il8, ov[n][3] * il8);
+                unsigned a0 = pk4_fp8(ov[0][0] * il8, ov[0][1] * il8, ov[0][2] * il8, ov[0][3] * il8), a1 = pk4_fp8(ov[1][0] * il8, ov[1][1] * il8, ov[1][2] * il8, ov[1][3] * il8);
+                unsigned a2 = pk4_fp8(ov[2][0] * il8, ov[2][1] * il8, ov[2][2] * il8, ov[2][3] * il8), a3 = pk4_fp8(ov[3][0] * il8, ov[3][1] * il8, ov[3][2] * il8, ov[3][3] * il8);
+                asm volatile("s_nop 1\n\tv_permlane32_swap_b32 %0, %2\n\tv_permlane32_swap_b32 %1, %3\n\ts_nop 1\n\tv_permlane16_swap_b32 %0, %1\n\tv_permlane16_swap_b32 %2, %3\n\ts_nop 1" : "+v"(a0), "+v"(a1), "+v"(a2), "+v"(a3));
+                *(u32x4*)op = (u32x4){a0, a1, a2, a3};
             }
             ATT_WAIT_BAR();
             u = un;
@@ -749,6 +823,7 @@
     const int half = 1 << (lane >> 4);
     const bf16_t* zb = Zg + (size_t)(b * SEQ) * NA + 8 * lane;
     bf16_t* ob = MIX + tl_off(b * SEQ, 256 + 8 * lane, KMIX);
+    const bool qodd = lane & 4; bf16_t* pa1 = ob + (qodd ? -512 + 32 : 0); u32x4 wprev = {0u, 0u, 0u, 0u};
     float S[8];
 #pragma unroll
     for (int e = 0; e < 8; ++e) S[e] = 0.f;
@@ -772,7 +847,18 @@
             u32x4 w;
             w.x = cvt_pk_bf16(S[0] * inv - v[0], S[1] * inv - v[1]); w.y = cvt_pk_bf16(S[2] * inv - v[2], S[3] * inv - v[3]);
             w.z = cvt_pk_bf16(S[4] * inv - v[4], S[5] * inv - v[5]); w.w = cvt_pk_bf16(S[6] * inv - v[6], S[7] * inv - v[7]);
-            *(u32x4*)(ob + (size_t)(t >> 4) * (KMIX / 32) * 512 + (t & 15) * 32) = w;
+            if ((k & 1) == 0) wprev = w;
+            else {
+                const u32x4 snd = qodd ? wprev : w; u32x4 rcv;
+                { const unsigned x0 = snd.x, x1 = snd.y, x2 = snd.z, x3 = snd.w;
+                  rcv.x = (unsigned)__builtin_amdgcn_mov_dpp(__builtin_amdgcn_mov_dpp((int)x0, 0x1B, 0xf, 0xf, true), 0x141, 0xf, 0xf, true);
+                  rcv.y = (unsigned)__builtin_amdgcn_mov_dpp(__builtin_amdgcn_mov_dpp((int)x1, 0x1B, 0xf, 0xf, true), 0x141, 0xf, 0xf, true);
+                  rcv.z = (unsigned)__builtin_amdgcn_mov_dpp(__builtin_amdgcn_mov_dpp((int)x2, 0x1B, 0xf, 0xf, true), 0x141, 0xf, 0xf, true);
+                  rcv.w = (unsigned)__builtin_amdgcn_mov_dpp(__builtin_amdgcn_mov_dpp((int)x3, 0x1B, 0xf, 0xf, true), 0x141, 0xf, 0xf, true); }
+                const u32x4 s1 = qodd ? rcv : wprev, s2 = qodd ? w : rcv;
+                const size_t ro = (size_t)((t - 1) >> 4) * (KMIX / 32) * 512 + ((t - 1) & 15) * 32;
+                *(u32x4*)(pa1 + ro) = s1; *(u32x4*)(pa1 + ro + 512) = s2;
+            }
             const float ma = (t + half < SEQ) ? 1.f : 0.f, ms = (t - half >= 0) ? 1.f : 0.f;
             float a[8], s[8]; up8(za[k], a); up8(zs[k], s);
 #pragma unroll
@@ -815,45 +901,47 @@
 
     if (IN(0)) { p0_prologue(F); if (BOTH(0)) GRID_BAR(); }
 
+#define FRAME_REFRESH() do { int l_ = (int)__builtin_amdgcn_mbcnt_hi(~0u, __builtin_amdgcn_mbcnt_lo(~0u, 0u)); asm volatile("" : "+v"(l_)); F.lane = l_; F.tid = F.wave * 64 + l_; } while (0)
     if (IN(1)) {
+        FRAME_REFRESH();
         { LAS float* gl = (LAS float*)(F.lds + LDS_GAIN_OFF);
           if (F.tid < 64) gl[F.tid] = F.gq[F.tid] * (0.125f * LOG2E); else if (F.tid < 128) gl[F.tid] = F.gk[F.tid - 64];
           __syncthreads(); }
         {
             pg8::Gemm g{(const bf16_t*)F.XN8, (const bf16_t*)F.Win8, M, 3 * NA, D / 2, 0x7a7a7a7au, 0x7f7f7f7fu};
-            pg8::StaticOrder S; S.init(M, 3 * NA, F.G, (int)blockIdx.x, 16);
+            pg8::StaticOrder S; S.init(M, 3 * NA, F.G, (int)blockIdx.x, 20);
             pg8::EpiIn E{F.QKVZ, (const LAS float*)(F.lds + LDS_GAIN_OFF), 0};
-            pg8::gemm_phase<pg8::EpiIn, pg8::StaticOrder, true, PG8_SP2, true, pg8::ALL8>(F.lds + RING_OFF, g, S, E);
+            pg8::gemm_phase<pg8::EpiIn, pg8::StaticOrder, true, PG8_SP2, true, pg8::ALL8>(F.lds + RING_OFF, g, S, E, F.wave);
         }
         {
             pg8::Gemm g{F.XN, F.Win_t + tl_off(3 * NA, 0, D), M, NA, D}; pg8::StaticOrder S; S.init(M, NA, F.G, (int)blockIdx.x);
             pg8::EpiIn E{F.QKVZ, (const LAS float*)(F.lds + LDS_GAIN_OFF), 6};
-            pg8::gemm_phase<pg8::EpiIn, pg8::StaticOrder, true, PG8_SP2>(F.lds + RING_OFF, g, S, E);
+            pg8::gemm_phase<pg8::EpiIn, pg8::StaticOrder, true, PG8_SP2>(F.lds + RING_OFF, g, S, E, F.wave);
         }
         if (BOTH(1)) GRID_BAR();
     }
 
-    if (IN(2)) { p2_mixer(F); if (BOTH(2)) GRID_BAR(); }
+    if (IN(2)) { FRAME_REFRESH(); p2_mixer(F); if (BOTH(2)) GRID_BAR(); }
 
     if (IN(3)) {
         pg8::Gemm g{F.MIX, F.Wout_t, M, D, KMIX, 0x7a7a7a7au, 0x7c7c7c7cu};
         pg8::StaticOrder S; S.init(M, D, F.G, (int)blockIdx.x);
         pg8::EpiOut E{F.XN, F.rrow, F.g1, F.XB, F.ss};
-        pg8::gemm_phase<pg8::EpiOut, pg8::StaticOrder, true, PG8_SP2, true, 4>(F.lds + RING_OFF, g, S, E);
+        pg8::gemm_phase<pg8::EpiOut, pg8::StaticOrder, true, PG8_SP2, true, 4>(F.lds + RING_OFF, g, S, E, F.wave);
         if (BOTH(3)) GRID_BAR();
     }
 
     if (IN(4)) {
         pg8::Gemm g{F.XB, F.Wgu_t, M, NGU, D}; pg8::RevOrder S; S.init(M, NGU, F.G, (int)blockIdx.x);
-        pg8::EpiGU E{F.ACT, F.ss};
-        pg8::gemm_phase<pg8::EpiGU, pg8::RevOrder, true, PG8_SP2>(F.lds + RING_OFF, g, S, E);
+        pg8::EpiGU E{F.ACT, F.ss, (unsigned)(size_t)(F.lds + RING_OFF + RING_BYTES), (const LAS float*)(F.lds + RING_OFF + RING_BYTES)};
+        pg8::gemm_phase<pg8::EpiGU, pg8::RevOrder, true, PG8_SP2>(F.lds + RING_OFF, g, S, E, F.wave);
         if (BOTH(4)) GRID_BAR();
     }
 
     if (IN(5)) {
         pg8::Gemm g{F.ACT, F.Wdn_t, M, D, FF}; pg8::StaticOrder S; S.init(M, D, F.G, (int)blockIdx.x);
         pg8::EpiDown E{F.XB, F.out};
-        pg8::gemm_phase<pg8::EpiDown, pg8::StaticOrder, true, PG8_SP2>(F.lds + RING_OFF, g, S, E);
+        pg8::gemm_phase<pg8::EpiDown, pg8::StaticOrder, true, PG8_SP2>(F.lds + RING_OFF, g, S, E, F.wave);
     }
 #undef IN
 #undef BOTH
```

Measured after the change: 1.313 ms. 6.6% less time.
